# Kernel tuning notes

Hardware: AMD Instinct MI355X
Metric: run time of the kernel (lower is better)

The kernel has to match this reference:

```python
"""Hybrid decoder layer: parallel head groups (Hymba-style) of multi-head latent attention
(DeepSeek-V3 style, low-rank compressed KV + decoupled rotary key) and a chunked causal
gMLP spatial-gating unit. Each branch is widened Mamba-style with a SiLU gate path.
Both branches read the same input, come from one combined input projection, are
concatenated over head groups and go through one output projection. Post-norm with
DeepNorm residual scaling: x <- LayerNorm(alpha * x + sublayer(x)).

Inputs:  x (BATCH, SEQ, D_MODEL) float32, positions (BATCH, SEQ) int32, weights.
Output:  (BATCH, SEQ, D_MODEL).
"""
import math
import jax, jax.numpy as jnp
from jax import lax
import numpy as np

D_MODEL = 1024
BATCH = 4
SEQ = 8192
DEPTH = 1

D_MIX = D_MODEL
MLA_HEADS = 8
MLA_NOPE = 64
MLA_ROPE = 32
MLA_V = 64
MLA_WIDTH = MLA_HEADS * MLA_V
Q_LORA = 256
KV_LORA = 128
ROPE_THETA = 10000.0
Q_BLOCK = 128
CHUNK = 128
G_HEADS = 8
G_WIDTH = D_MIX - MLA_WIDTH
G_HEAD_DIM = G_WIDTH // G_HEADS
D_IN = Q_LORA + KV_LORA + MLA_ROPE + MLA_WIDTH + 3 * G_WIDTH
DN_ALPHA = (2.0 * DEPTH) ** 0.25
DN_BETA = (8.0 * DEPTH) ** -0.25
EPS = 1e-5


def _rmsnorm(x, g):
    xf = x.astype(jnp.float32)
    y = xf * lax.rsqrt(jnp.mean(xf * xf, axis=-1, keepdims=True) + EPS)
    return (y * g.astype(jnp.float32)).astype(x.dtype)


def _layernorm(x, g, b):
    xf = x.astype(jnp.float32)
    mu = jnp.mean(xf, axis=-1, keepdims=True)
    var = jnp.mean(jnp.square(xf - mu), axis=-1, keepdims=True)
    y = (xf - mu) * lax.rsqrt(var + EPS)
    return (y * g.astype(jnp.float32) + b.astype(jnp.float32)).astype(x.dtype)


def _rope(t, positions):
    half = MLA_ROPE // 2
    inv_freq = 1.0 / (ROPE_THETA ** (jnp.arange(half, dtype=jnp.float32) / half))
    ang = positions.astype(jnp.float32)[..., None] * inv_freq
    cos = jnp.cos(ang)[:, :, None, :].astype(t.dtype)
    sin = jnp.sin(ang)[:, :, None, :].astype(t.dtype)
    t1, t2 = t[..., :half], t[..., half:]
    return jnp.concatenate([t1 * cos - t2 * sin, t1 * sin + t2 * cos], axis=-1)


def _causal_attention(q, k, v):
    b, s, h, dqk = q.shape
    dv = v.shape[-1]
    nb = s // Q_BLOCK
    scale = 1.0 / math.sqrt(dqk)
    qb = q.reshape(b, nb, Q_BLOCK, h, dqk).transpose(1, 0, 2, 3, 4)
    kpos = jnp.arange(s)

    def one_block(args):
        qi, i = args
        sc = jnp.einsum('bqhd,bkhd->bhqk', qi, k).astype(jnp.float32) * scale
        qpos = i * Q_BLOCK + jnp.arange(Q_BLOCK)
        mask = kpos[None, :] <= qpos[:, None]
        sc = jnp.where(mask[None, None], sc, -jnp.inf)
        p = jax.nn.softmax(sc, axis=-1).astype(v.dtype)
        return jnp.einsum('bhqk,bkhd->bqhd', p, v)

    o = lax.map(one_block, (qb, jnp.arange(nb)))
    return o.transpose(1, 0, 2, 3, 4).reshape(b, s, h, dv)


def setup_inputs(seed: int = 0) -> dict:
    key = jax.random.key(seed)
    ks = jax.random.split(key, 16)
    f32 = jnp.float32
    x = jax.random.normal(ks[0], (BATCH, SEQ, D_MODEL), f32)
    positions = jnp.broadcast_to(jnp.arange(SEQ, dtype=jnp.int32)[None, :], (BATCH, SEQ))
    w_in = jax.random.normal(ks[1], (D_MODEL, D_IN), f32) * D_MODEL ** -0.5
    q_norm_g = 1.0 + 0.02 * jax.random.normal(ks[2], (Q_LORA,), f32)
    w_uq = jax.random.normal(ks[3], (Q_LORA, MLA_HEADS * (MLA_NOPE + MLA_ROPE)), f32) * Q_LORA ** -0.5
    kv_norm_g = 1.0 + 0.02 * jax.random.normal(ks[4], (KV_LORA,), f32)
    w_ukv = jax.random.normal(ks[5], (KV_LORA, MLA_HEADS * (MLA_NOPE + MLA_V)), f32) * KV_LORA ** -0.5
    sgu_norm_g = 1.0 + 0.02 * jax.random.normal(ks[6], (G_WIDTH,), f32)
    sgu_norm_b = 0.02 * jax.random.normal(ks[7], (G_WIDTH,), f32)
    w_spatial = jax.random.normal(ks[8], (G_HEADS, CHUNK, CHUNK), f32) * CHUNK ** -0.5
    b_spatial = 1.0 + 0.02 * jax.random.normal(ks[9], (G_HEADS, CHUNK), f32)
    w_out = jax.random.normal(ks[10], (D_MIX, D_MODEL), f32) * (D_MIX ** -0.5) * DN_BETA
    ln_g = 1.0 + 0.02 * jax.random.normal(ks[11], (D_MODEL,), f32)
    ln_b = 0.02 * jax.random.normal(ks[12], (D_MODEL,), f32)
    return {"x": x, "positions": positions, "w_in": w_in, "q_norm_g": q_norm_g,
            "w_uq": w_uq, "kv_norm_g": kv_norm_g, "w_ukv": w_ukv,
            "sgu_norm_g": sgu_norm_g, "sgu_norm_b": sgu_norm_b,
            "w_spatial": w_spatial, "b_spatial": b_spatial, "w_out": w_out,
            "ln_g": ln_g, "ln_b": ln_b}


def _hybrid_mixer(h, positions, w_in, q_norm_g, w_uq, kv_norm_g, w_ukv,
                  sgu_norm_g, sgu_norm_b, w_spatial, b_spatial, w_out):
    b, s, _ = h.shape
    proj = jnp.einsum('bsd,de->bse', h, w_in)
    splits = np.cumsum([Q_LORA, KV_LORA, MLA_ROPE, MLA_WIDTH, G_WIDTH, G_WIDTH]).tolist()
    c_q, c_kv, k_rope, z_a, u, v = jnp.split(proj, splits, axis=-1)[:6]
    z_b = proj[..., splits[-1]:]

    q = jnp.einsum('bsr,re->bse', _rmsnorm(c_q, q_norm_g), w_uq)
    q = q.reshape(b, s, MLA_HEADS, MLA_NOPE + MLA_ROPE)
    q_nope, q_rope = q[..., :MLA_NOPE], _rope(q[..., MLA_NOPE:], positions)
    kv = jnp.einsum('bsr,re->bse', _rmsnorm(c_kv, kv_norm_g), w_ukv)
    kv = kv.reshape(b, s, MLA_HEADS, MLA_NOPE + MLA_V)
    k_nope, val = kv[..., :MLA_NOPE], kv[..., MLA_NOPE:]
    k_r = jnp.broadcast_to(_rope(k_rope[:, :, None, :], positions), (b, s, MLA_HEADS, MLA_ROPE))
    qf = jnp.concatenate([q_nope, q_rope], axis=-1)
    kf = jnp.concatenate([k_nope, k_r], axis=-1)
    attn = _causal_attention(qf, kf, val).reshape(b, s, MLA_WIDTH)
    out_a = attn * jax.nn.silu(z_a)

    u = jax.nn.gelu(u, approximate=False)
    v = _layernorm(jax.nn.gelu(v, approximate=False), sgu_norm_g, sgu_norm_b)
    nc = s // CHUNK
    vc = v.reshape(b, nc, CHUNK, G_HEADS, G_HEAD_DIM)
    causal = jnp.tril(jnp.ones((CHUNK, CHUNK), dtype=bool))
    w_s = jnp.where(causal[None], w_spatial, 0.0).astype(v.dtype)
    sv = jnp.einsum('hts,bcshd->bcthd', w_s, vc) + b_spatial.T[None, None, :, :, None]
    sgu = u * sv.reshape(b, s, G_WIDTH)
    out_b = sgu * jax.nn.silu(z_b)

    merged = jnp.concatenate([out_a, out_b], axis=-1)
    return jnp.einsum('bse,ed->bsd', merged, w_out)


def reference(x, positions, w_in, q_norm_g, w_uq, kv_norm_g, w_ukv,
              sgu_norm_g, sgu_norm_b, w_spatial, b_spatial, w_out, ln_g, ln_b):
    h = x
    for _ in range(DEPTH):
        y = _hybrid_mixer(h, positions, w_in, q_norm_g, w_uq, kv_norm_g, w_ukv,
                          sgu_norm_g, sgu_norm_b, w_spatial, b_spatial, w_out)
        h = _layernorm(DN_ALPHA * h + y, ln_g, ln_b)
    return h
```

## Files before the change

### kernel.hip

```cpp
#include <hip/hip_runtime.h>
#include <hip/hip_cooperative_groups.h>
#include <cstdio>
#include <cstdint>
namespace cg = cooperative_groups;
namespace pg8 {
#define PG8_LAS __attribute__((address_space(3)))
typedef unsigned short bf16_t;
typedef short bf16x8 __attribute__((ext_vector_type(8)));
typedef float f32x4 __attribute__((ext_vector_type(4)));
typedef unsigned u32x4 __attribute__((ext_vector_type(4)));
constexpr int BM = 256, BK = 64, HALF = 128, HTB = HALF * BK * 2  , STAGE_BYTES = 8 * HTB, NXCD = 8, WGM = 8;

__host__ __device__ __forceinline__ int lds_byte(int r, int c) { const int st = (r >> 4) * 2 + (c >> 5), rr = r & 15, cc = c & 31, ob = rr * 64 + cc * 2; return st * 1024 + (ob ^ (((ob >> 9) & 1) << 5)); }
__host__ __device__ __forceinline__ void stage_rc(int b, int& R, int& C) { const int st = b / 1024, sb = b % 1024, swz = sb ^ (((sb >> 9) & 1) << 5); R = (st >> 1) * 16 + swz / 64; C = (st & 1) * 32 + (swz % 64) / 2; }
__host__ __device__ __forceinline__ int perm32(int rho) { const int n = rho >> 4, i = rho & 15; return 8 * (i >> 2) + 4 * n + (i & 3); }

struct Unit { int pm, pn; };
struct Gemm { const bf16_t* A; const bf16_t* Bt; int M, N, K; };

struct StaticOrder {
    int nM, nN, nwg, G, c;
    __host__ __device__ void init(int M, int N, int G_, int c_) { nM = M / BM; nN = N / BM; nwg = nM * nN; G = G_; c = c_; }
    __host__ __device__ bool next(int i, Unit& u) const {
        const long L = (long)i * G + c; if (L >= nwg) return false;
        int wgid = (int)L; { const int q = nwg / NXCD, r = nwg % NXCD, xcd = wgid % NXCD, off = wgid / NXCD; wgid = (xcd < r ? xcd * (q + 1) : r * (q + 1) + (xcd - r) * q) + off; }
        const int nig = WGM * nN, gid = wgid / nig, fm = gid * WGM, gsz = (nM - fm) < WGM ? (nM - fm) : WGM;
        u.pm = fm + ((wgid % nig) % gsz); u.pn = (wgid % nig) / gsz; return true;
    }
    __device__ __forceinline__ void a_ready(const Unit&) const {}
    __device__ __forceinline__ void done(const Unit&) const {}
};

__device__ __forceinline__ unsigned cvt_pk_bf16(float lo, float hi) { unsigned r; asm volatile("v_cvt_pk_bf16_f32 %0, %1, %2" : "=v"(r) : "v"(lo), "v"(hi)); return r; }
typedef float f32x2 __attribute__((ext_vector_type(2)));
__device__ __forceinline__ f32x2 gelu_pk(f32x2 v) {
    const f32x2 av = __builtin_elementwise_abs(v), d = av * 0.2316418882f + 1.0f;
    f32x2 t; t.x = __builtin_amdgcn_rcpf(d.x); t.y = __builtin_amdgcn_rcpf(d.y);
    f32x2 q = t * 0.5307027145f + (-0.7265760135f); q = q * t + 0.7107068705f; q = q * t + (-0.142248368f); q = q * t + 0.127414796f; q = q * t;
    const f32x2 s = (v * v) * (-0.72134752044f);
    f32x2 e; e.x = __builtin_amdgcn_exp2f(s.x); e.y = __builtin_amdgcn_exp2f(s.y);
    const f32x2 m = v * (q * e), r = v - m;
    f32x2 o; o.x = v.x < 0.f ? m.x : r.x; o.y = v.y < 0.f ? m.y : r.y; return o;
}

template <int ACT  > struct EpiBf16 {
    static constexpr bool PERM = true, AFTER_DRAIN = false; static_assert(ACT == 0 || ACT == 1, "EpiBf16: ACT is 0 (none) or 1 (gelu_pk)");
    bf16_t* O; int ldc; const float* bias; int split_cols; size_t split_stride; float scale0;
    __device__ __forceinline__ void operator()(const f32x4 (&acc)[2][2][4][2], const Unit& u, int wr, int wc, int fr, int fq) const {
        const int row0 = u.pm * BM + wr * 64 + fr; int colt = u.pn * BM; bf16_t* base = O;
        float sc = 1.f; if (split_cols) { const int t = colt / split_cols; base += (size_t)t * split_stride; colt -= t * split_cols; if (t == 0) sc = scale0; }
        const int col0 = colt + wc * 32 + 8 * fq, bcol0 = u.pn * BM + wc * 32 + 8 * fq;
        f32x4 bv[2][2];
#pragma unroll
        for (int bj = 0; bj < 2; ++bj)
#pragma unroll
            for (int n = 0; n < 2; ++n) bv[bj][n] = bias ? *(const f32x4*)(bias + bcol0 + bj * HALF + 4 * n) : (f32x4){0.f, 0.f, 0.f, 0.f};
#pragma unroll
        for (int ai = 0; ai < 2; ++ai)
#pragma unroll
            for (int m = 0; m < 4; ++m) { bf16_t* rowp = base + (size_t)(row0 + ai * HALF + m * 16) * ldc + col0;
#pragma unroll
                for (int bj = 0; bj < 2; ++bj) { f32x4 v0 = acc[ai][bj][m][0] + bv[bj][0], v1 = acc[ai][bj][m][1] + bv[bj][1];
                    if (ACT == 1) { f32x2 a = gelu_pk((f32x2){v0[0], v0[1]}), b = gelu_pk((f32x2){v0[2], v0[3]}), c = gelu_pk((f32x2){v1[0], v1[1]}), d = gelu_pk((f32x2){v1[2], v1[3]});
                        v0 = (f32x4){a.x, a.y, b.x, b.y}; v1 = (f32x4){c.x, c.y, d.x, d.y}; }
                    v0 = v0 * sc; v1 = v1 * sc; u32x4 w; w.x = cvt_pk_bf16(v0[0], v0[1]); w.y = cvt_pk_bf16(v0[2], v0[3]); w.z = cvt_pk_bf16(v1[0], v1[1]); w.w = cvt_pk_bf16(v1[2], v1[3]);
                    *(u32x4*)(rowp + bj * HALF) = w; } }
    }
};
template <class Epi, class Sched, bool ALIGN_EPI = false, bool SP2 = false>
__device__ __forceinline__ void gemm_phase(PG8_LAS unsigned char* lds, const Gemm g, const Sched& S, const Epi& E) {
    int tid_ = threadIdx.x; asm volatile("" : "+v"(tid_));
    const int tid = tid_, wid = __builtin_amdgcn_readfirstlane(tid >> 6), lane = tid & 63, wr = wid >> 2, wc = wid & 3, fr = lane & 15, fq = lane >> 4;
    const int K = g.K, nt = K / BK;
    unsigned voffA[2], voffB[2];
#pragma unroll
    for (int i = 0; i < 2; ++i) { int R, C; stage_rc(tid * 16 + i * 8192, R, C); const int Rb = Epi::PERM ? ((R & ~31) + perm32(R & 31)) : R;
        voffA[i] = (unsigned)(R * K + C) * 2u; voffB[i] = (unsigned)(Rb * K + C) * 2u; }
    const size_t kstep = (size_t)(BK * 2);
    const size_t hstep = (size_t)HALF * K * 2;
    const size_t tstep = 2 * hstep;
    const unsigned ldsw = (unsigned)wid * 1024u;
    const int aoff = lds_byte(wr * 64 + fr, fq * 8), boff = lds_byte(wc * 32 + fr, fq * 8);
#define PG8_SA(b, h) (((b) * 2 + (h)) * HTB)
#define PG8_SB(b, h) ((4 + (b) * 2 + (h)) * HTB)
#define PG8_STAGE(bufoff, gbase, voff) do { _Pragma("unroll") for (int _i = 0; _i < 2; ++_i) \
        __builtin_amdgcn_global_load_lds((const unsigned*)((const char*)(gbase) + (voff)[_i]), (PG8_LAS unsigned*)(lds + (bufoff) + ldsw + _i * 8192), 16, 0, 0); } while (0)
#define PG8_LDA(dst, b, h) do { _Pragma("unroll") for (int m = 0; m < 4; ++m) _Pragma("unroll") for (int k = 0; k < 2; ++k) dst[m][k] = *(const PG8_LAS bf16x8*)(lds + PG8_SA(b, h) + aoff + m * 2048 + k * 1024); } while (0)
#define PG8_LDB(dst, b, h) do { _Pragma("unroll") for (int n = 0; n < 2; ++n) _Pragma("unroll") for (int k = 0; k < 2; ++k) dst[n][k] = *(const PG8_LAS bf16x8*)(lds + PG8_SB(b, h) + boff + n * 2048 + k * 1024); } while (0)
#define PG8_MMA(ai, bj, At, Bt) do { __builtin_amdgcn_s_setprio(1); _Pragma("unroll") for (int m = 0; m < 4; ++m) _Pragma("unroll") for (int n = 0; n < 2; ++n) _Pragma("unroll") for (int k = 0; k < 2; ++k) \
        acc[ai][bj][m][n] = __builtin_amdgcn_mfma_f32_16x16x32_bf16(Bt[n][k], At[m][k], acc[ai][bj][m][n], 0, 0, 0); __builtin_amdgcn_s_setprio(0); } while (0)
#define PG8_WAIT_V(n) asm volatile("s_waitcnt vmcnt(" #n ")" ::: "memory")
#define PG8_WAIT_L(n) asm volatile("s_waitcnt lgkmcnt(" #n ")" ::: "memory")
#define PG8_BAR __builtin_amdgcn_s_barrier()
#define PG8_SCHED __builtin_amdgcn_sched_barrier(0)
    Unit cur, nxt; int ui = 0;
    if (!S.next(0, cur)) return;
    f32x4 acc[2][2][4][2];
#pragma unroll
    for (int a = 0; a < 2; ++a)
#pragma unroll
        for (int b = 0; b < 2; ++b)
#pragma unroll
            for (int m = 0; m < 4; ++m)
#pragma unroll
                for (int n = 0; n < 2; ++n) acc[a][b][m][n] = (f32x4){0.f, 0.f, 0.f, 0.f};
    bf16x8 At[4][2], B0[2][2], B1[2][2];
    const char* cA = (const char*)g.A + (size_t)cur.pm * tstep; const char* cB = (const char*)g.Bt + (size_t)cur.pn * tstep;
    S.a_ready(cur);
    if constexpr (SP2) {
        PG8_STAGE(PG8_SB(0, 0), cB, voffB); PG8_STAGE(PG8_SB(0, 1), cB + hstep, voffB); PG8_STAGE(PG8_SA(0, 0), cA, voffA); PG8_STAGE(PG8_SA(0, 1), cA + hstep, voffA);
        if (wr == 1) PG8_BAR;
        PG8_WAIT_V(2); PG8_BAR;
        PG8_STAGE(PG8_SB(1, 0), cB + kstep, voffB); PG8_STAGE(PG8_SA(1, 0), cA + kstep, voffA); PG8_STAGE(PG8_SB(1, 1), cB + hstep + kstep, voffB);
        PG8_WAIT_V(6); PG8_BAR;
    } else {
        PG8_STAGE(PG8_SB(0, 0), cB, voffB); PG8_STAGE(PG8_SA(0, 0), cA, voffA); PG8_STAGE(PG8_SB(0, 1), cB + hstep, voffB); PG8_STAGE(PG8_SA(0, 1), cA + hstep, voffA);
        if (wr == 1) PG8_BAR;
        PG8_WAIT_V(4); PG8_BAR;
        PG8_STAGE(PG8_SB(1, 0), cB + kstep, voffB); PG8_STAGE(PG8_SA(1, 0), cA + kstep, voffA); PG8_STAGE(PG8_SB(1, 1), cB + hstep + kstep, voffB);
        PG8_WAIT_V(6); PG8_BAR;
    }
    for (;;) {
        const bool has_next = S.next(ui + 1, nxt);
        const char* nA = has_next ? (const char*)g.A + (size_t)nxt.pm * tstep : cA; const char* nB = has_next ? (const char*)g.Bt + (size_t)nxt.pn * tstep : cB;
        for (int t = 0; t < nt; t += 2) {
            const bool last = (t == nt - 2);
            const char* a1 = cA + (size_t)(t + 1) * kstep;
            const char* a2 = last ? nA : cA + (size_t)(t + 2) * kstep; const char* b2 = last ? nB : cB + (size_t)(t + 2) * kstep;
            const char* a3 = a2 + kstep; const char* b3 = b2 + kstep;
            if (last && has_next) S.a_ready(nxt);
            if constexpr (SP2) {
            PG8_LDB(B0, 0, 0); PG8_LDB(B1, 0, 1); PG8_SCHED; PG8_LDA(At, 0, 0); PG8_STAGE(PG8_SA(1, 1), a1 + hstep, voffA);
            PG8_WAIT_V(8); PG8_WAIT_L(0); PG8_BAR; PG8_MMA(0, 0, At, B0); PG8_MMA(0, 1, At, B1); PG8_BAR; PG8_SCHED;
            PG8_LDA(At, 0, 1); PG8_STAGE(PG8_SB(0, 0), b2, voffB); PG8_STAGE(PG8_SB(0, 1), b2 + hstep, voffB); PG8_STAGE(PG8_SA(0, 0), a2, voffA);
            PG8_WAIT_V(8); PG8_WAIT_L(0); PG8_BAR; PG8_MMA(1, 0, At, B0); PG8_MMA(1, 1, At, B1); PG8_BAR; PG8_SCHED;
            PG8_LDB(B0, 1, 0); PG8_LDB(B1, 1, 1); PG8_SCHED; PG8_LDA(At, 1, 0); PG8_STAGE(PG8_SA(0, 1), a2 + hstep, voffA);
            PG8_WAIT_V(8); PG8_WAIT_L(0); PG8_BAR; PG8_MMA(0, 0, At, B0); PG8_MMA(0, 1, At, B1); PG8_BAR; PG8_SCHED;
            PG8_LDA(At, 1, 1); PG8_STAGE(PG8_SB(1, 0), b3, voffB); PG8_STAGE(PG8_SB(1, 1), b3 + hstep, voffB); PG8_STAGE(PG8_SA(1, 0), a3, voffA);
            PG8_WAIT_V(8); PG8_WAIT_L(0); PG8_BAR; PG8_MMA(1, 0, At, B0); PG8_MMA(1, 1, At, B1); PG8_BAR; PG8_SCHED;
            } else {
            PG8_LDB(B0, 0, 0); PG8_SCHED; PG8_LDA(At, 0, 0); PG8_STAGE(PG8_SA(1, 1), a1 + hstep, voffA);
            PG8_WAIT_L(8); PG8_BAR; PG8_WAIT_L(0); PG8_MMA(0, 0, At, B0); PG8_BAR; PG8_SCHED;
            PG8_LDB(B1, 0, 1); PG8_STAGE(PG8_SB(0, 0), b2, voffB);
            PG8_BAR; PG8_WAIT_L(0); PG8_MMA(0, 1, At, B1); PG8_BAR;
            PG8_LDA(At, 0, 1); PG8_STAGE(PG8_SA(0, 0), a2, voffA);
            PG8_BAR; PG8_WAIT_L(0); PG8_MMA(1, 0, At, B0); PG8_BAR; PG8_SCHED;
            PG8_STAGE(PG8_SB(0, 1), b2 + hstep, voffB);
            PG8_WAIT_V(6); PG8_BAR; PG8_MMA(1, 1, At, B1); PG8_BAR;
            PG8_LDB(B0, 1, 0); PG8_SCHED; PG8_LDA(At, 1, 0); PG8_STAGE(PG8_SA(0, 1), a2 + hstep, voffA);
            PG8_WAIT_L(8); PG8_BAR; PG8_WAIT_L(0); PG8_MMA(0, 0, At, B0); PG8_BAR; PG8_SCHED;
            PG8_LDB(B1, 1, 1); PG8_STAGE(PG8_SB(1, 0), b3, voffB);
            PG8_BAR; PG8_WAIT_L(0); PG8_MMA(0, 1, At, B1); PG8_BAR;
            PG8_LDA(At, 1, 1); PG8_STAGE(PG8_SA(1, 0), a3, voffA);
            PG8_BAR; PG8_WAIT_L(0); PG8_MMA(1, 0, At, B0); PG8_BAR; PG8_SCHED;
            PG8_STAGE(PG8_SB(1, 1), b3 + hstep, voffB);
            PG8_WAIT_V(6); PG8_BAR; PG8_MMA(1, 1, At, B1); PG8_BAR;
            }
        }
        if constexpr (ALIGN_EPI) { if (wr == 0) PG8_BAR; }
        if constexpr (!Epi::AFTER_DRAIN) { E(acc, cur, wr, wc, fr, fq); S.done(cur); }
        if (!has_next) break;
#pragma unroll
        for (int a = 0; a < 2; ++a)
#pragma unroll
            for (int b = 0; b < 2; ++b)
#pragma unroll
                for (int m = 0; m < 4; ++m)
#pragma unroll
                    for (int n = 0; n < 2; ++n) acc[a][b][m][n] = (f32x4){0.f, 0.f, 0.f, 0.f};
        cur = nxt; cA = nA; cB = nB; ++ui;
        if constexpr (ALIGN_EPI) { if (wr == 1) PG8_BAR; }
    }
    PG8_WAIT_V(0);
    if constexpr (!ALIGN_EPI) { if (wr == 0) PG8_BAR; }
    PG8_BAR;
    if constexpr (Epi::AFTER_DRAIN) { E.fused(acc, cur, wr, wc, fr, fq, lds, wid, lane); S.done(cur); }
#undef PG8_SA
#undef PG8_SB
#undef PG8_STAGE
#undef PG8_LDA
#undef PG8_LDB
#undef PG8_MMA
#undef PG8_WAIT_V
#undef PG8_WAIT_L
#undef PG8_BAR
#undef PG8_SCHED
}
}
#ifndef MK_SPLIT
#define MK_SPLIT 0
#endif
namespace mk {
#define LAS __attribute__((address_space(3)))
typedef unsigned short bf16_t;
typedef short bf16x8 __attribute__((ext_vector_type(8)));
typedef short s16x4 __attribute__((ext_vector_type(4)));
typedef float f32x4 __attribute__((ext_vector_type(4)));
typedef float f32x2 __attribute__((ext_vector_type(2)));
typedef float f32x16 __attribute__((ext_vector_type(16)));
typedef unsigned u32x4 __attribute__((ext_vector_type(4)));
typedef unsigned u32x2 __attribute__((ext_vector_type(2)));
using pg8::Unit;

constexpr int BATCH = 4, SEQ = 8192, DM = 1024, T = BATCH * SEQ, NH = 8;
constexpr int D_IN = 2464, N_IN = 2560;
constexpr float EPS = 1e-5f;
constexpr float DN_ALPHA = 1.189207115002721f;
constexpr float QSCALE = 0.10206207261596575f * 1.4426950408889634f;
constexpr int NWAVES = 8, NTHREADS = 512;

constexpr size_t MiB = 1u << 20;
constexpr size_t WS_WIN = 2 * MiB, WS_WUQ = 8 * MiB, WS_WUKV = 9 * MiB, WS_WOUT = 10 * MiB, WS_WSP = 12 * MiB;
constexpr size_t WS_SSQQ = 13 * MiB, WS_SSQKV = 13 * MiB + 512 * 1024, WS_VSTAT = 14 * MiB;
constexpr size_t WS_XB = 32 * MiB, WS_CQ = 96 * MiB, WS_CKV = 112 * MiB, WS_KR = 120 * MiB;
constexpr size_t WS_SZA = 128 * MiB, WS_GU = 160 * MiB, WS_GV = 192 * MiB, WS_SZB = 224 * MiB;
constexpr size_t WS_QN = 256 * MiB, WS_QR = 288 * MiB, WS_KN = 304 * MiB, WS_VV = 336 * MiB, WS_MG = 368 * MiB, WS_END = 432 * MiB;

constexpr size_t WS_BAR = 0, BAR_BYTES = 16384;
constexpr int LDS_MISC = 131072 + 320;
constexpr int LDS_BYTES = 147456;

__device__ const float INVF[16] = {1.0f, 0.5623413324356079f, 0.3162277638912201f, 0.17782793939113617f, 0.10000000149011612f, 0.05623412877321243f,
    0.03162277862429619f, 0.017782794311642647f, 0.009999999776482582f, 0.005623413249850273f, 0.003162277862429619f, 0.0017782794311642647f,
    0.0010000000474974513f, 0.000562341301701963f, 0.0003162277862429619f, 0.00017782794020604342f};

__device__ __forceinline__ unsigned cvt2(float lo, float hi) { return pg8::cvt_pk_bf16(lo, hi); }
__device__ __forceinline__ u32x4 pack8(const f32x4 a, const f32x4 b) { u32x4 w; w.x = cvt2(a[0], a[1]); w.y = cvt2(a[2], a[3]); w.z = cvt2(b[0], b[1]); w.w = cvt2(b[2], b[3]); return w; }
__device__ __forceinline__ u32x2 pack4(const f32x4 a) { u32x2 w; w.x = cvt2(a[0], a[1]); w.y = cvt2(a[2], a[3]); return w; }
__device__ __forceinline__ float bf_lo(unsigned u) { return __uint_as_float(u << 16); }
__device__ __forceinline__ float bf_hi(unsigned u) { return __uint_as_float(u & 0xffff0000u); }
__device__ __forceinline__ f32x4 unpack4(const u32x2 w) { return (f32x4){bf_lo(w.x), bf_hi(w.x), bf_lo(w.y), bf_hi(w.y)}; }
__device__ __forceinline__ float silu_f(float x) { return x / (1.f + __expf(-x)); }
__device__ __forceinline__ f32x4 silu4(const f32x4 v) { return (f32x4){silu_f(v[0]), silu_f(v[1]), silu_f(v[2]), silu_f(v[3])}; }
__device__ __forceinline__ f32x4 gelu4(const f32x4 v) { const f32x2 a = pg8::gelu_pk((f32x2){v[0], v[1]}), b = pg8::gelu_pk((f32x2){v[2], v[3]}); return (f32x4){a.x, a.y, b.x, b.y}; }
__device__ __forceinline__ float sum4(const f32x4 v) { return (v[0] + v[1]) + (v[2] + v[3]); }
__device__ __forceinline__ float ssq4(const f32x4 v) { return (v[0] * v[0] + v[1] * v[1]) + (v[2] * v[2] + v[3] * v[3]); }
__device__ __forceinline__ float quad_sum(float s) { s += __shfl_xor(s, 16); s += __shfl_xor(s, 32); return s; }
__device__ __forceinline__ float wave_sum(float v) {
#pragma unroll
    for (int o = 1; o < 64; o <<= 1) v += __shfl_xor(v, o);
    return v;
}
__device__ __forceinline__ void rope4(const f32x4 t1, const f32x4 t2, int pos, int fq, f32x4& o1, f32x4& o2) {
    const float pf = (float)pos;
#pragma unroll
    for (int e = 0; e < 4; ++e) {
        const float ang = pf * INVF[4 * fq + e];
        const double x = (double)ang * 0.15915494309189535;
        const float fr = (float)(x - __builtin_rint(x));
        const float s = __builtin_amdgcn_sinf(fr), c = __builtin_amdgcn_cosf(fr);
        o1[e] = t1[e] * c - t2[e] * s; o2[e] = t1[e] * s + t2[e] * c;
    }
}

struct EpiInProj {
    static constexpr bool PERM = true, AFTER_DRAIN = false;
    bf16_t *CQ, *CKV, *KR, *ACT; float *SSQQ, *SSQKV, *VSTAT; const int* pos;
    __device__ __forceinline__ void operator()(const f32x4 (&acc)[2][2][4][2], const Unit& u, int wr, int wc, int fr, int fq) const {
        asm volatile("" : "+v"(fr), "+v"(fq));
        const int pn = u.pn, row0 = u.pm * 256 + wr * 64 + fr, cw = wc * 32 + 8 * fq;
        if (pn == 0) {
#pragma unroll
            for (int ai = 0; ai < 2; ++ai)
#pragma unroll
                for (int m = 0; m < 4; ++m) { const size_t row = row0 + ai * 128 + m * 16; float ss = 0.f;
#pragma unroll
                    for (int bj = 0; bj < 2; ++bj) { const f32x4 v0 = acc[ai][bj][m][0], v1 = acc[ai][bj][m][1]; ss += ssq4(v0) + ssq4(v1);
                        *(u32x4*)(CQ + row * 256 + bj * 128 + cw) = pack8(v0, v1); }
                    ss = quad_sum(ss); if (fq == 0) SSQQ[row * 4 + wc] = ss; }
        } else if (pn == 1) {
#pragma unroll
            for (int ai = 0; ai < 2; ++ai)
#pragma unroll
                for (int m = 0; m < 4; ++m) { const size_t row = row0 + ai * 128 + m * 16;
                    const f32x4 v0 = acc[ai][0][m][0], v1 = acc[ai][0][m][1]; float ss = ssq4(v0) + ssq4(v1);
                    *(u32x4*)(CKV + row * 128 + cw) = pack8(v0, v1);
                    ss = quad_sum(ss); if (fq == 0) SSQKV[row * 4 + wc] = ss;
                    if (wc == 0) { f32x4 o1, o2; rope4(acc[ai][1][m][0], acc[ai][1][m][1], pos[row], fq, o1, o2);
                        *(u32x2*)(KR + row * 32 + 4 * fq) = pack4(o1); *(u32x2*)(KR + row * 32 + 16 + 4 * fq) = pack4(o2); } }
        } else {
            const int seg = (pn - 2) >> 1, half = (pn - 2) & 1;
            bf16_t* dst = ACT + (size_t)seg * (16u << 20);
            const bool is_gelu = (seg == 1 || seg == 2);
#pragma unroll
            for (int ai = 0; ai < 2; ++ai)
#pragma unroll
                for (int m = 0; m < 4; ++m) { const size_t row = row0 + ai * 128 + m * 16; float s1 = 0.f, s2 = 0.f;
#pragma unroll
                    for (int bj = 0; bj < 2; ++bj) { f32x4 v0 = acc[ai][bj][m][0], v1 = acc[ai][bj][m][1];
                        if (is_gelu) { v0 = gelu4(v0); v1 = gelu4(v1); } else { v0 = silu4(v0); v1 = silu4(v1); }
                        s1 += sum4(v0) + sum4(v1); s2 += ssq4(v0) + ssq4(v1);
                        *(u32x4*)(dst + row * 512 + half * 256 + bj * 128 + cw) = pack8(v0, v1); }
                    if (seg == 2) { s1 = quad_sum(s1); s2 = quad_sum(s2); if (fq == 0) *(f32x2*)(VSTAT + (row * 8 + half * 4 + wc) * 2) = (f32x2){s1, s2}; } }
        }
    }
};
struct EpiQUp {
    static constexpr bool PERM = true, AFTER_DRAIN = false;
    bf16_t *QN, *QR; const float* SSQQ; const int* pos;
    __device__ __forceinline__ void operator()(const f32x4 (&acc)[2][2][4][2], const Unit& u, int wr, int wc, int fr, int fq) const {
        asm volatile("" : "+v"(fr), "+v"(fq));
        const int pn = u.pn, row0 = u.pm * 256 + wr * 64 + fr, cw = wc * 32 + 8 * fq;
#pragma unroll
        for (int ai = 0; ai < 2; ++ai)
#pragma unroll
            for (int m = 0; m < 4; ++m) { const size_t row = row0 + ai * 128 + m * 16;
                const f32x4 sq = *(const f32x4*)(SSQQ + row * 4);
                const float sc = QSCALE / sqrtf(sum4(sq) * (1.f / 256.f) + EPS);
                if (pn < 2) {
#pragma unroll
                    for (int bj = 0; bj < 2; ++bj) *(u32x4*)(QN + row * 512 + pn * 256 + bj * 128 + cw) = pack8(acc[ai][bj][m][0] * sc, acc[ai][bj][m][1] * sc);
                } else { const int p = pos[row];
#pragma unroll
                    for (int bj = 0; bj < 2; ++bj) { const int head = bj * 4 + wc; f32x4 o1, o2; rope4(acc[ai][bj][m][0] * sc, acc[ai][bj][m][1] * sc, p, fq, o1, o2);
                        *(u32x2*)(QR + row * 256 + head * 32 + 4 * fq) = pack4(o1); *(u32x2*)(QR + row * 256 + head * 32 + 16 + 4 * fq) = pack4(o2); asm volatile("" ::: "memory"); } }
                asm volatile("" ::: "memory");
            }
    }
};
struct EpiKVUp {
    static constexpr bool PERM = true, AFTER_DRAIN = false;
    bf16_t *KN; const float* SSQKV;
    __device__ __forceinline__ void operator()(const f32x4 (&acc)[2][2][4][2], const Unit& u, int wr, int wc, int fr, int fq) const {
        asm volatile("" : "+v"(fr), "+v"(fq));
        const int pn = u.pn, row0 = u.pm * 256 + wr * 64 + fr, cw = wc * 32 + 8 * fq;
        bf16_t* dst = KN + (size_t)(pn >> 1) * (16u << 20) + (pn & 1) * 256;
#pragma unroll
        for (int ai = 0; ai < 2; ++ai)
#pragma unroll
            for (int m = 0; m < 4; ++m) { const size_t row = row0 + ai * 128 + m * 16;
                const f32x4 sq = *(const f32x4*)(SSQKV + row * 4);
                const float sc = 1.f / sqrtf(sum4(sq) * (1.f / 128.f) + EPS);
#pragma unroll
                for (int bj = 0; bj < 2; ++bj) *(u32x4*)(dst + row * 512 + bj * 128 + cw) = pack8(acc[ai][bj][m][0] * sc, acc[ai][bj][m][1] * sc); }
    }
};
struct EpiOut {
    static constexpr bool PERM = true, AFTER_DRAIN = false;
    const float* x; float* out;
    __device__ __forceinline__ void operator()(const f32x4 (&acc)[2][2][4][2], const Unit& u, int wr, int wc, int fr, int fq) const {
        asm volatile("" : "+v"(fr), "+v"(fq));
        const int row0 = u.pm * 256 + wr * 64 + fr, col0 = u.pn * 256 + wc * 32 + 8 * fq;
#pragma unroll
        for (int ai = 0; ai < 2; ++ai)
#pragma unroll
            for (int m = 0; m < 4; ++m) { const size_t off = (size_t)(row0 + ai * 128 + m * 16) * DM + col0;
#pragma unroll
                for (int bj = 0; bj < 2; ++bj) { const f32x4 x0 = *(const f32x4*)(x + off + bj * 128), x1 = *(const f32x4*)(x + off + bj * 128 + 4);
                    *(f32x4*)(out + off + bj * 128) = x0 * DN_ALPHA + acc[ai][bj][m][0]; *(f32x4*)(out + off + bj * 128 + 4) = x1 * DN_ALPHA + acc[ai][bj][m][1]; } }
    }
};

__device__ __forceinline__ int rope_perm(int pp) { const int fq = pp >> 3, j = pp & 7; return (j < 4) ? 4 * fq + j : 16 + 4 * fq + (j - 4); }
__device__ __forceinline__ int src_col(int kind, int n) {
    if (kind == 0) {
        if (n < 384) return n; if (n < 416) return 384 + rope_perm(n - 384); if (n < 512) return -1; return n - 96;
    } else if (kind == 1) {
        if (n < 512) return (n >> 6) * 96 + (n & 63); const int p = n - 512; return (p >> 5) * 96 + 64 + rope_perm(p & 31);
    } else if (kind == 2) {
        if (n < 512) return (n >> 6) * 128 + (n & 63); const int p = n - 512; return (p >> 6) * 128 + 64 + (p & 63);
    }
    return n;
}
__device__ __forceinline__ void transpose_item(const float* W, int K, int Nsrc, int Ndst, bf16_t* WT, int kind, const float* kscale, LAS float* scr, int item, int lane) {
    const int nblk = Ndst / 32, kb = item / nblk, nb = item % nblk, k0 = 64 * kb, n0 = 32 * nb;
    const int sc = src_col(kind, n0 + (lane & 31));
#pragma unroll 8
    for (int i = 0; i < 32; ++i) { const int kk = 2 * i + (lane >> 5); float v = 0.f;
        if (sc >= 0) { v = W[(size_t)(k0 + kk) * Nsrc + sc]; if (kscale) v *= kscale[k0 + kk]; }
        scr[kk * 33 + (lane & 31)] = v; }
    asm volatile("s_waitcnt lgkmcnt(0)" ::: "memory");
    const int c = lane & 7;
#pragma unroll
    for (int j = 0; j < 4; ++j) { const int n = (lane >> 3) + 8 * j; const LAS float* s = scr + (8 * c) * 33 + n;
        u32x4 o; o.x = cvt2(s[0 * 33], s[1 * 33]); o.y = cvt2(s[2 * 33], s[3 * 33]); o.z = cvt2(s[4 * 33], s[5 * 33]); o.w = cvt2(s[6 * 33], s[7 * 33]);
        *(u32x4*)(WT + (size_t)(n0 + n) * K + k0 + 8 * c) = o; }
    asm volatile("s_waitcnt lgkmcnt(0)" ::: "memory");
}

__device__ __forceinline__ int crow(int r, int hi) { return (r & 3) + 8 * (r >> 2) + 4 * hi; }
__device__ __forceinline__ s16x4 vtr(const LAS unsigned char* p) { typedef short v4i16_t __attribute__((ext_vector_type(4)));
    return __builtin_bit_cast(s16x4, __builtin_amdgcn_ds_read_tr16_b64_v4i16((LAS v4i16_t*)p)); }
constexpr int ATT_KSLOT = 12288, ATT_VSLOT = 8192, ATT_VOFF = 2 * ATT_KSLOT;
struct AttT { const bf16_t *QN, *QR, *KN, *KR, *VV, *SZA; bf16_t* MG; };

__device__ __forceinline__ void attn_unit(int b, int h, int qb, const AttT& A, LAS unsigned char* lds) {
    int tid_ = threadIdx.x; asm volatile("" : "+v"(tid_));
    const int tid = tid_, lane = tid & 63, r32 = lane & 31, hi = lane >> 5;
    const int wid = __builtin_amdgcn_readfirstlane(tid >> 6);
    const size_t rowbase = (size_t)b * SEQ; const int q0 = qb * 256;
    const size_t qrow = rowbase + q0 + wid * 32 + r32;
    bf16x8 qf[6];
#pragma unroll
    for (int d0 = 0; d0 < 4; ++d0) qf[d0] = *(const bf16x8*)(A.QN + qrow * 512 + h * 64 + d0 * 16 + hi * 8);
#pragma unroll
    for (int d0 = 0; d0 < 2; ++d0) qf[4 + d0] = *(const bf16x8*)(A.QR + qrow * 256 + h * 32 + d0 * 16 + hi * 8);
    const int NT = (q0 + 256) / 64, tl = (q0 + wid * 32) >> 6;
    const bf16_t* kn_src = A.KN + (rowbase + lane) * 512 + h * 64 + wid * 8;
    const bf16_t* kr_src = A.KR + (rowbase + lane) * 32 + (wid & 3) * 8;
    const bf16_t* v_src = A.VV + (rowbase + (wid & 3) * 16 + (lane >> 2)) * 512 + h * 64 + (wid >> 2) * 32 + (lane & 3) * 8;
    const int kn_dst = wid * 1024 + lane * 16, kr_dst = (8 + (wid & 3)) * 1024 + lane * 16, v_dst = ATT_VOFF + wid * 1024 + lane * 16;
    u32x4 rk0, rk1 = (u32x4){0u, 0u, 0u, 0u}, rv;
#define ATT_LOAD(t) do { rk0 = *(const u32x4*)(kn_src + (size_t)(t) * 64 * 512); if (wid < 4) rk1 = *(const u32x4*)(kr_src + (size_t)(t) * 64 * 32); rv = *(const u32x4*)(v_src + (size_t)(t) * 64 * 512); } while (0)
#define ATT_STORE(buf) do { *(LAS u32x4*)(lds + (buf) * ATT_KSLOT + kn_dst) = rk0; if (wid < 4) *(LAS u32x4*)(lds + (buf) * ATT_KSLOT + kr_dst) = rk1; *(LAS u32x4*)(lds + (buf) * ATT_VSLOT + v_dst) = rv; } while (0)
    ATT_LOAD(0); ATT_STORE(0);
    __syncthreads();
    float m_run = -INFINITY, l_run = 0.f;
    f32x16 o0, o1;
#pragma unroll
    for (int r = 0; r < 16; ++r) { o0[r] = 0.f; o1[r] = 0.f; }
    const int kfb = hi * 1024 + r32 * 16;
    const int vfb = ATT_VOFF + (4 * hi + ((lane & 15) >> 2)) * 64 + ((lane >> 4) & 1) * 32 + (lane & 3) * 8;
    for (int t = 0; t < NT; ++t) {
        const int cur = t & 1;
        if (t + 1 < NT) ATT_LOAD(t + 1);
        if (t <= tl) {
            const LAS unsigned char* kb = lds + cur * ATT_KSLOT + kfb;
            f32x16 p0, p1;
#pragma unroll
            for (int r = 0; r < 16; ++r) { p0[r] = 0.f; p1[r] = 0.f; }
#pragma unroll
            for (int d0 = 0; d0 < 6; ++d0) {
                const bf16x8 k0 = *(const LAS bf16x8*)(kb + d0 * 2048), k1 = *(const LAS bf16x8*)(kb + d0 * 2048 + 512);
                p0 = __builtin_amdgcn_mfma_f32_32x32x16_bf16(k0, qf[d0], p0, 0, 0, 0);
                p1 = __builtin_amdgcn_mfma_f32_32x32x16_bf16(k1, qf[d0], p1, 0, 0, 0);
            }
            if (t == tl) {
                const int qrel = q0 + wid * 32 + r32 - 64 * t;
#pragma unroll
                for (int r = 0; r < 16; ++r) { const int kv = crow(r, hi); if (kv > qrel) p0[r] = -INFINITY; if (kv + 32 > qrel) p1[r] = -INFINITY; }
            }
            float mx = fmaxf(p0[0], p1[0]);
#pragma unroll
            for (int r = 1; r < 16; ++r) mx = fmaxf(mx, fmaxf(p0[r], p1[r]));
            mx = fmaxf(mx, __shfl_xor(mx, 32));
            const float m_new = fmaxf(m_run, mx);
            const float alpha = __builtin_amdgcn_exp2f(m_run - m_new);
            float ls = 0.f;
#pragma unroll
            for (int r = 0; r < 16; ++r) { p0[r] = __builtin_amdgcn_exp2f(p0[r] - m_new); p1[r] = __builtin_amdgcn_exp2f(p1[r] - m_new); ls += p0[r] + p1[r]; }
            l_run = l_run * alpha + ls; m_run = m_new;
            if (__any(alpha != 1.f)) {
#pragma unroll
                for (int r = 0; r < 16; ++r) { o0[r] *= alpha; o1[r] *= alpha; }
            }
            bf16x8 pf[4];
            { u32x4 w;
              w.x = cvt2(p0[0], p0[1]); w.y = cvt2(p0[2], p0[3]); w.z = cvt2(p0[4], p0[5]); w.w = cvt2(p0[6], p0[7]); pf[0] = __builtin_bit_cast(bf16x8, w);
              w.x = cvt2(p0[8], p0[9]); w.y = cvt2(p0[10], p0[11]); w.z = cvt2(p0[12], p0[13]); w.w = cvt2(p0[14], p0[15]); pf[1] = __builtin_bit_cast(bf16x8, w);
              w.x = cvt2(p1[0], p1[1]); w.y = cvt2(p1[2], p1[3]); w.z = cvt2(p1[4], p1[5]); w.w = cvt2(p1[6], p1[7]); pf[2] = __builtin_bit_cast(bf16x8, w);
              w.x = cvt2(p1[8], p1[9]); w.y = cvt2(p1[10], p1[11]); w.z = cvt2(p1[12], p1[13]); w.w = cvt2(p1[14], p1[15]); pf[3] = __builtin_bit_cast(bf16x8, w); }
            const LAS unsigned char* vb = lds + cur * ATT_VSLOT + vfb;
#pragma unroll
            for (int ks = 0; ks < 4; ++ks) {
                const s16x4 a0 = vtr(vb + ks * 1024), a1 = vtr(vb + ks * 1024 + 512), b0 = vtr(vb + 4096 + ks * 1024), b1 = vtr(vb + 4096 + ks * 1024 + 512);
                const bf16x8 va = (bf16x8){a0[0], a0[1], a0[2], a0[3], a1[0], a1[1], a1[2], a1[3]}, vbq = (bf16x8){b0[0], b0[1], b0[2], b0[3], b1[0], b1[1], b1[2], b1[3]};
                o0 = __builtin_amdgcn_mfma_f32_32x32x16_bf16(va, pf[ks], o0, 0, 0, 0);
                o1 = __builtin_amdgcn_mfma_f32_32x32x16_bf16(vbq, pf[ks], o1, 0, 0, 0);
            }
        }
        if (t + 1 < NT) ATT_STORE(cur ^ 1);
        __syncthreads();
    }
#undef ATT_LOAD
#undef ATT_STORE
    const float inv = 1.f / (l_run + __shfl_xor(l_run, 32));
    const bf16_t* zrow = A.SZA + qrow * 512 + h * 64; bf16_t* orow = A.MG + qrow * 1024 + h * 64;
#pragma unroll
    for (int j = 0; j < 4; ++j) { const int d = 8 * j + 4 * hi;
        const f32x4 z0 = unpack4(*(const u32x2*)(zrow + d)), z1 = unpack4(*(const u32x2*)(zrow + 32 + d));
        const f32x4 a = (f32x4){o0[4 * j], o0[4 * j + 1], o0[4 * j + 2], o0[4 * j + 3]} * inv * z0, c = (f32x4){o1[4 * j], o1[4 * j + 1], o1[4 * j + 2], o1[4 * j + 3]} * inv * z1;
        *(u32x2*)(orow + d) = pack4(a); *(u32x2*)(orow + 32 + d) = pack4(c); }
}

struct SguT { const bf16_t *GV, *GU, *SZB, *WSP; const float *VSTAT, *g, *bta, *bsp; bf16_t* MG; };
__device__ __forceinline__ void sgu_unit(int chunk, int h, const SguT& S, LAS unsigned char* lds) {
    int tid_ = threadIdx.x; asm volatile("" : "+v"(tid_));
    const int tid = tid_, lane = tid & 63, r32 = lane & 31, hi = lane >> 5;
    const int wid = __builtin_amdgcn_readfirstlane(tid >> 6);
    const size_t row0 = (size_t)chunk * 128;
    {
        const int s = tid >> 2, ch = tid & 3; const size_t row = row0 + s;
        const f32x4* st = (const f32x4*)(S.VSTAT + row * 16);
        const f32x4 a = st[0], b = st[1], c = st[2], d = st[3];
        const float s1 = (a[0] + a[2]) + (b[0] + b[2]) + (c[0] + c[2]) + (d[0] + d[2]), s2 = (a[1] + a[3]) + (b[1] + b[3]) + (c[1] + c[3]) + (d[1] + d[3]);
        const float mean = s1 * (1.f / 512.f), var = fmaxf(s2 * (1.f / 512.f) - mean * mean, 0.f), rstd = 1.f / sqrtf(var + EPS);
#pragma unroll
        for (int dh = 0; dh < 2; ++dh) { const int c0 = h * 64 + dh * 32 + ch * 8;
            const u32x4 raw = *(const u32x4*)(S.GV + row * 512 + c0);
            const f32x4 g0 = *(const f32x4*)(S.g + c0), g1 = *(const f32x4*)(S.g + c0 + 4), b0 = *(const f32x4*)(S.bta + c0), b1 = *(const f32x4*)(S.bta + c0 + 4);
            f32x4 v0 = (f32x4){bf_lo(raw.x), bf_hi(raw.x), bf_lo(raw.y), bf_hi(raw.y)}, v1 = (f32x4){bf_lo(raw.z), bf_hi(raw.z), bf_lo(raw.w), bf_hi(raw.w)};
            v0 = (v0 - mean) * rstd * g0 + b0; v1 = (v1 - mean) * rstd * g1 + b1;
            *(LAS u32x4*)(lds + dh * 8192 + s * 64 + ch * 16) = pack8(v0, v1); }
    }
    __syncthreads();
    const int db = wid & 1, tb = wid >> 1, t = 32 * tb + r32, nks = 2 * tb + 2;
    f32x16 acc;
#pragma unroll
    for (int r = 0; r < 16; ++r) acc[r] = 0.f;
    const LAS unsigned char* vb = lds + db * 8192 + (8 * hi + ((lane & 15) >> 2)) * 64 + ((lane >> 4) & 1) * 32 + (lane & 3) * 8;
    const bf16_t* wrow = S.WSP + ((size_t)h * 128 + t) * 128 + 8 * hi;
    for (int ks = 0; ks < nks; ++ks) {
        const s16x4 a0 = vtr(vb + ks * 1024), a1 = vtr(vb + ks * 1024 + 256);
        const bf16x8 va = (bf16x8){a0[0], a0[1], a0[2], a0[3], a1[0], a1[1], a1[2], a1[3]};
        const bf16x8 wf = *(const bf16x8*)(wrow + 16 * ks);
        acc = __builtin_amdgcn_mfma_f32_32x32x16_bf16(va, wf, acc, 0, 0, 0);
    }
    const float bias = S.bsp[h * 128 + t];
    const size_t row = row0 + t; const int cbase = h * 64 + 32 * db;
#pragma unroll
    for (int j = 0; j < 4; ++j) { const int c = cbase + 8 * j + 4 * hi;
        const f32x4 gu = unpack4(*(const u32x2*)(S.GU + row * 512 + c)), zb = unpack4(*(const u32x2*)(S.SZB + row * 512 + c));
        const f32x4 sv = (f32x4){acc[4 * j], acc[4 * j + 1], acc[4 * j + 2], acc[4 * j + 3]} + bias;
        *(u32x2*)(S.MG + row * 1024 + 512 + c) = pack4(sv * gu * zb); }
    __syncthreads();
}

#define XB_TMO      128
#define XB_XCNT(j)  (256  + 64 * (j))
#define XB_XSUB(j)  (1280 + 64 * (j))
#define XB_XGEN(j)  (2304 + 64 * (j))
#define XB_TOP      3328
#define XB_TOPGEN   3392
#define XCD_BAR_WORDS 3456
#define XB_SPIN_CAP (1u << 18)

__device__ __forceinline__ unsigned xb_ld(unsigned* p)              { return __hip_atomic_load(p, __ATOMIC_RELAXED, __HIP_MEMORY_SCOPE_AGENT); }
__device__ __forceinline__ unsigned xb_add(unsigned* p, unsigned v) { return __hip_atomic_fetch_add(p, v, __ATOMIC_RELAXED, __HIP_MEMORY_SCOPE_AGENT); }
__device__ __forceinline__ unsigned xb_xcc_id() { return (unsigned)__builtin_amdgcn_s_getreg((3 << 11) | 20) & 0xFu; }
#define XB_SPIN(cond, bar) do { unsigned _sp = 0; while (cond) { __builtin_amdgcn_s_sleep(1); \
    if ((++_sp & 255u) == 0u) { if (xb_ld(&(bar)[XB_TMO])) break; if (_sp > XB_SPIN_CAP) { atomicAdd(&(bar)[XB_TMO], 1u); break; } } } } while (0)

struct XcdBarrier {
    unsigned* bar; unsigned x;
    volatile LAS unsigned* st;
};

__device__ __forceinline__ XcdBarrier xcd_barrier_post(unsigned* bar, volatile LAS unsigned* st) {
    XcdBarrier b; b.bar = bar; b.x = xb_xcc_id(); b.st = st;
    if (threadIdx.x == 0) (void)xb_add(&bar[XB_XCNT(b.x)], 1u);
    return b;
}
__device__ __forceinline__ void xcd_barrier_complete(unsigned* bar, unsigned x, unsigned& nloc, unsigned& nx) {
    const unsigned G = gridDim.x * gridDim.y * gridDim.z;
    unsigned sum, cnt, mine, sp = 0u;
    for (;;) {
        sum = 0u; cnt = 0u; mine = 0u;
#pragma unroll
        for (unsigned j = 0; j < 16; ++j) { const unsigned c = xb_ld(&bar[XB_XCNT(j)]); sum += c; cnt += (c > 0u) ? 1u : 0u; mine = (j == x) ? c : mine; }
        if (sum == G) break;
        __builtin_amdgcn_s_sleep(1);
        if ((++sp & 255u) == 0u) { if (xb_ld(&bar[XB_TMO])) break; if (sp > XB_SPIN_CAP) { atomicAdd(&bar[XB_TMO], 1u); break; } }
    }
    nloc = mine > 0u ? mine : 1u; nx = cnt > 0u ? cnt : 1u;
}

__device__ __forceinline__ void xcd_barrier(const XcdBarrier& b) {
    asm volatile("s_waitcnt vmcnt(0)" ::: "memory");
    __syncthreads();
    if (threadIdx.x == 0) {
        unsigned* bar = b.bar;
        __builtin_amdgcn_s_waitcnt(0);
        unsigned nloc = b.st[0], nx = b.st[1];
        if (nloc == 0u) { xcd_barrier_complete(bar, b.x, nloc, nx); b.st[0] = nloc; b.st[1] = nx; }
        const unsigned old = xb_add(&bar[XB_XSUB(b.x)], 1u);
        const unsigned gen = old / nloc;
        if (old + 1u == (gen + 1u) * nloc) {
            __builtin_amdgcn_fence(__ATOMIC_RELEASE, "agent");
            asm volatile("s_waitcnt vmcnt(0)" ::: "memory");
            const unsigned og = xb_add(&bar[XB_TOP], 1u);
            const unsigned tg = og / nx;
            if (og + 1u == (tg + 1u) * nx) xb_add(&bar[XB_TOPGEN], 1u);
            else XB_SPIN(xb_ld(&bar[XB_TOPGEN]) == tg, bar);
            __builtin_amdgcn_fence(__ATOMIC_ACQUIRE, "agent");
            xb_add(&bar[XB_XGEN(b.x)], 1u);
            asm volatile("s_waitcnt vmcnt(0)" ::: "memory");
        } else {
            XB_SPIN(xb_ld(&bar[XB_XGEN(b.x)]) == gen, bar);
            __builtin_amdgcn_fence(__ATOMIC_ACQUIRE, "agent");
            asm volatile("s_waitcnt vmcnt(0)" ::: "memory");
        }
    }
    __syncthreads();
}

struct Args { const float* in[14]; float* out; unsigned char* ws; int ph_lo, ph_hi; };
static_assert(WS_GU - WS_SZA == 32 * MiB && WS_GV - WS_GU == 32 * MiB && WS_SZB - WS_GV == 32 * MiB && WS_VV - WS_KN == 32 * MiB, "epilogue pointer arithmetic");
static_assert(sizeof(Args) == 14 * 8 + 8 + 8 + 8, "Args has no padding");

__global__ void __launch_bounds__(NTHREADS, 2) mk_fwd(Args args) {
    extern __shared__ __attribute__((aligned(16))) unsigned char lds_raw[];
    LAS unsigned char* lds = (LAS unsigned char*)lds_raw;
    if (threadIdx.x < 32) ((LAS unsigned*)(lds + 131072))[threadIdx.x + 64] = 0u;
    __syncthreads();
    XcdBarrier bar = xcd_barrier_post((unsigned*)(args.ws + WS_BAR), (volatile LAS unsigned*)(lds + LDS_MISC));
    if (args.ph_lo < 0) cg::this_grid().sync();
    const int G = gridDim.x, bx = blockIdx.x, vcu = (G % 8 == 0) ? (bx % 8) * (G / 8) + bx / 8 : bx;
    const int lo = args.ph_lo, hi = args.ph_hi;
    const float* x = args.in[0]; const int* pos = (const int*)args.in[1];
#define WSPTR(name, type, off) unsigned char* name##_b = args.ws; asm volatile("" : "+s"(name##_b)); type* name = (type*)(name##_b + (off))
#ifndef MK_REP
#define MK_REP 0
#endif
#define REP(k) for (int rep_ = 0; rep_ < 1 + ((MK_REP >> (k)) & 1); ++rep_)
#ifndef MK_PHASES
#define MK_PHASES 63
#endif
#define IN(k) (((MK_PHASES >> (k)) & 1) && lo <= (k) && (k) < hi)
#define SEAM(k) do { if (IN(k) && IN((k) + 1)) { xcd_barrier(bar); } } while (0)

    if (IN(0)) REP(0) {
        const float *w_in = args.in[2], *q_g = args.in[3], *w_uq = args.in[4], *kv_g = args.in[5], *w_ukv = args.in[6], *w_sp = args.in[9], *w_out = args.in[11];
        WSPTR(WIN, bf16_t, WS_WIN); bf16_t *WUQ = WIN + (WS_WUQ - WS_WIN) / 2, *WUKV = WIN + (WS_WUKV - WS_WIN) / 2, *WOUT = WIN + (WS_WOUT - WS_WIN) / 2, *WSP = WIN + (WS_WSP - WS_WIN) / 2, *XB = WIN + (WS_XB - WS_WIN) / 2;
        int tid = threadIdx.x; asm volatile("" : "+v"(tid)); const int lane = tid & 63, wave = __builtin_amdgcn_readfirstlane(tid >> 6);
        LAS float* scr = (LAS float*)(lds + wave * 16384);
        const int gw = vcu * NWAVES + wave, NGW = G * NWAVES;
        constexpr int I_IN = (DM / 64) * (N_IN / 32), I_UQ = (256 / 64) * (768 / 32), I_UKV = (128 / 64) * (1024 / 32), I_OUT = (DM / 64) * (DM / 32);
        for (int it = gw; it < I_IN + I_UQ + I_UKV + I_OUT; it += NGW) {
            int r = it;
            if (r < I_IN) { transpose_item(w_in, DM, D_IN, N_IN, WIN, 0, nullptr, scr, r, lane); continue; } r -= I_IN;
            if (r < I_UQ) { transpose_item(w_uq, 256, 768, 768, WUQ, 1, q_g, scr, r, lane); continue; } r -= I_UQ;
            if (r < I_UKV) { transpose_item(w_ukv, 128, 1024, 1024, WUKV, 2, kv_g, scr, r, lane); continue; } r -= I_UKV;
            transpose_item(w_out, DM, DM, DM, WOUT, 3, nullptr, scr, r, lane);
        }
        const int gt = vcu * NTHREADS + tid, NGT = G * NTHREADS;
        for (int i = gt; i < NH * 128 * 128 / 8; i += NGT) {
            const int e = i * 8, tt = (e >> 7) & 127, s0 = e & 127;
            const f32x4 a = *(const f32x4*)(w_sp + e), b = *(const f32x4*)(w_sp + e + 4); f32x4 a2, b2;
#pragma unroll
            for (int j = 0; j < 4; ++j) { a2[j] = (s0 + j <= tt) ? a[j] : 0.f; b2[j] = (s0 + 4 + j <= tt) ? b[j] : 0.f; }
            *(u32x4*)(WSP + e) = pack8(a2, b2);
        }
        for (int i = gt; i < T * DM / 8; i += NGT) {
            const f32x4 a = *(const f32x4*)(x + (size_t)i * 8), b = *(const f32x4*)(x + (size_t)i * 8 + 4);
            *(u32x4*)(XB + (size_t)i * 8) = pack8(a, b);
        }
    }
    SEAM(0);
    if (IN(1)) REP(1) {
        WSPTR(WIN, bf16_t, WS_WIN); bf16_t *XB = WIN + (WS_XB - WS_WIN) / 2, *CQ = WIN + (WS_CQ - WS_WIN) / 2, *CKV = WIN + (WS_CKV - WS_WIN) / 2, *KR = WIN + (WS_KR - WS_WIN) / 2, *SZA = WIN + (WS_SZA - WS_WIN) / 2;
        float *SSQQ = (float*)(WIN + (WS_SSQQ - WS_WIN) / 2), *SSQKV = (float*)(WIN + (WS_SSQKV - WS_WIN) / 2), *VSTAT = (float*)(WIN + (WS_VSTAT - WS_WIN) / 2);
        pg8::Gemm g{XB, WIN, T, N_IN, DM}; pg8::StaticOrder S; S.init(T, N_IN, G, bx);
        EpiInProj E{CQ, CKV, KR, SZA, SSQQ, SSQKV, VSTAT, pos};
        pg8::gemm_phase<EpiInProj, pg8::StaticOrder, true, true>(lds, g, S, E);
    }
    SEAM(1);
    if (IN(2)) REP(2) {
        WSPTR(WIN, bf16_t, WS_WIN); bf16_t *WUQ = WIN + (WS_WUQ - WS_WIN) / 2, *WUKV = WIN + (WS_WUKV - WS_WIN) / 2, *CQ = WIN + (WS_CQ - WS_WIN) / 2, *CKV = WIN + (WS_CKV - WS_WIN) / 2, *QN = WIN + (WS_QN - WS_WIN) / 2, *QR = WIN + (WS_QR - WS_WIN) / 2, *KN = WIN + (WS_KN - WS_WIN) / 2;
        float *SSQQ = (float*)(WIN + (WS_SSQQ - WS_WIN) / 2), *SSQKV = (float*)(WIN + (WS_SSQKV - WS_WIN) / 2);
        { pg8::Gemm g{CQ, WUQ, T, 768, 256}; pg8::StaticOrder S; S.init(T, 768, G, bx);
          EpiQUp E{QN, QR, SSQQ, pos};
          pg8::gemm_phase<EpiQUp, pg8::StaticOrder, true, true>(lds, g, S, E); }
        { pg8::Gemm g{CKV, WUKV, T, 1024, 128}; pg8::StaticOrder S; S.init(T, 1024, G, bx);
          EpiKVUp E{KN, SSQKV};
          pg8::gemm_phase<EpiKVUp, pg8::StaticOrder, true, true>(lds, g, S, E); }
    }
    SEAM(2);
    if (IN(3)) {
        const float *sgu_g = args.in[7], *sgu_b = args.in[8], *b_sp = args.in[10];
        WSPTR(WIN, bf16_t, WS_WIN); bf16_t *WSP = WIN + (WS_WSP - WS_WIN) / 2, *KR = WIN + (WS_KR - WS_WIN) / 2, *SZA = WIN + (WS_SZA - WS_WIN) / 2, *GU = WIN + (WS_GU - WS_WIN) / 2, *GV = WIN + (WS_GV - WS_WIN) / 2, *SZB = WIN + (WS_SZB - WS_WIN) / 2,
            *QN = WIN + (WS_QN - WS_WIN) / 2, *QR = WIN + (WS_QR - WS_WIN) / 2, *KN = WIN + (WS_KN - WS_WIN) / 2, *VV = WIN + (WS_VV - WS_WIN) / 2, *MG = WIN + (WS_MG - WS_WIN) / 2;
        float* VSTAT = (float*)(WIN + (WS_VSTAT - WS_WIN) / 2);
        const AttT A{QN, QR, KN, KR, VV, SZA, MG};
        REP(3) for (int idx = vcu; idx < BATCH * NH * 32; idx += G) {
            const int i = idx >> 8, v = idx & 255, bh = v >> 3, s = v & 7;
            const int qb = (i == 0) ? s : (i == 1) ? 15 - s : (i == 2) ? 16 + s : 31 - s;
            attn_unit(bh >> 3, bh & 7, qb, A, lds);
        }
        const SguT Sg{GV, GU, SZB, WSP, VSTAT, sgu_g, sgu_b, b_sp, MG};
        REP(6) for (int idx = vcu; idx < (T / 128) * NH; idx += G) sgu_unit(idx >> 3, idx & 7, Sg, lds);
    }
    SEAM(3);
    if (IN(4)) REP(4) {
        WSPTR(WIN, bf16_t, WS_WIN); bf16_t *WOUT = WIN + (WS_WOUT - WS_WIN) / 2, *MG = WIN + (WS_MG - WS_WIN) / 2;
        pg8::Gemm g{MG, WOUT, T, DM, DM}; pg8::StaticOrder S; S.init(T, DM, G, bx);
        EpiOut E{x, args.out};
        pg8::gemm_phase<EpiOut, pg8::StaticOrder, true, true>(lds, g, S, E);
    }
    SEAM(4);
    if (IN(5)) REP(5) {
        const float *ln_g = args.in[12], *ln_b = args.in[13];
        int tid = threadIdx.x; asm volatile("" : "+v"(tid)); const int lane = tid & 63, wave = __builtin_amdgcn_readfirstlane(tid >> 6);
        const int gw = vcu * NWAVES + wave, NGW = G * NWAVES;
        f32x4 gg[4], bb[4];
#pragma unroll
        for (int j = 0; j < 4; ++j) { gg[j] = *(const f32x4*)(ln_g + 4 * lane + 256 * j); bb[j] = *(const f32x4*)(ln_b + 4 * lane + 256 * j); }
        for (int m = gw; m < T; m += NGW) {
            f32x4* rowp = (f32x4*)(args.out + (size_t)m * DM) + lane;
            f32x4 v[4]; float s = 0.f;
#pragma unroll
            for (int j = 0; j < 4; ++j) { v[j] = rowp[64 * j]; s += sum4(v[j]); }
            const float mean = wave_sum(s) * (1.f / DM); float s2 = 0.f;
#pragma unroll
            for (int j = 0; j < 4; ++j) { v[j] = v[j] - mean; s2 += ssq4(v[j]); }
            const float rstd = 1.f / sqrtf(wave_sum(s2) * (1.f / DM) + EPS);
#pragma unroll
            for (int j = 0; j < 4; ++j) rowp[64 * j] = v[j] * rstd * gg[j] + bb[j];
        }
    }
#undef IN
#undef SEAM
}
}

extern "C" void kernel_launch(void* const* d_in, const int* in_sizes, int n_in, void* d_out, int out_size, void* d_ws, size_t ws_size, hipStream_t stream) {
    using namespace mk;
    static int grid = 0;
    if (grid == 0) {
        if (n_in != 14 || in_sizes[0] != T * DM || out_size != T * DM || ws_size < WS_END) {
            fprintf(stderr, "kernel_launch: unexpected problem (n_in %d, in0 %d, out %d, ws %zu)\n", n_in, n_in > 0 ? in_sizes[0] : -1, out_size, ws_size); grid = -1; return; }
        int dev = 0, cus = 0, per_cu = 0;
        if (hipGetDevice(&dev) != hipSuccess || hipDeviceGetAttribute(&cus, hipDeviceAttributeMultiprocessorCount, dev) != hipSuccess) { grid = -1; return; }
        if (hipFuncSetAttribute((const void*)mk_fwd, hipFuncAttributeMaxDynamicSharedMemorySize, LDS_BYTES) != hipSuccess) { fprintf(stderr, "kernel_launch: hipFuncSetAttribute failed\n"); grid = -1; return; }
        if (hipOccupancyMaxActiveBlocksPerMultiprocessor(&per_cu, (const void*)mk_fwd, NTHREADS, LDS_BYTES) != hipSuccess || per_cu < 1) {
            fprintf(stderr, "kernel_launch: occupancy query reports %d workgroups per CU\n", per_cu); (void)hipGetLastError(); grid = -1; return; }
        grid = cus;
    }
    if (grid < 0) return;
    if (hipMemsetAsync((char*)d_ws + WS_BAR, 0, BAR_BYTES, stream) != hipSuccess) { fprintf(stderr, "kernel_launch: memset failed\n"); return; }
    Args a{};
    for (int i = 0; i < 14; ++i) a.in[i] = (const float*)d_in[i];
    a.out = (float*)d_out; a.ws = (unsigned char*)d_ws;
#if MK_SPLIT
    for (int p = 0; p < 6; ++p) { a.ph_lo = p; a.ph_hi = p + 1; hipLaunchKernelGGL(mk_fwd, dim3(grid), dim3(NTHREADS), LDS_BYTES, stream, a); }
#else
    a.ph_lo = 0; a.ph_hi = 6;
    void* kargs[] = {&a};
    const hipError_t e = hipLaunchCooperativeKernel((const void*)mk_fwd, dim3(grid), dim3(NTHREADS), kargs, LDS_BYTES, stream);
    if (e != hipSuccess) fprintf(stderr, "kernel_launch: cooperative launch failed: %s (grid %d)\n", hipGetErrorString(e), grid);
#endif
}
```

Measured before the change: 1.039 ms.

## Use lazy softmax rescaling in attention and global address space pointers

Rewrites the attention inner loop to fold the running max offset into the QK MFMA accumulator init and rescale only when the tile max jumps by more than a threshold, removing per-tile exp/max rescaling work. K and V fragments are prefetched from LDS into registers ahead of the MFMAs with sched barriers, and cross-half reductions use permlane32_swap instead of shuffles. All global pointers are tagged with address_space(1) so the compiler emits global instead of flat loads and stores. The thresholded rescaling risks larger exp2 inputs and precision drift, and the register prefetch raises VGPR pressure.

```diff
diff --git a/kernel.hip b/kernel.hip
--- a/kernel.hip
+++ b/kernel.hip
@@ -192,6 +192,7 @@
 #endif
 namespace mk {
 #define LAS __attribute__((address_space(3)))
+#define GAS __attribute__((address_space(1)))
 typedef unsigned short bf16_t;
 typedef short bf16x8 __attribute__((ext_vector_type(8)));
 typedef short s16x4 __attribute__((ext_vector_type(4)));
@@ -255,7 +256,7 @@
 
 struct EpiInProj {
     static constexpr bool PERM = true, AFTER_DRAIN = false;
-    bf16_t *CQ, *CKV, *KR, *ACT; float *SSQQ, *SSQKV, *VSTAT; const int* pos;
+    bf16_t *CQ, *CKV, *KR, *ACT; GAS float *SSQQ, *SSQKV, *VSTAT; const GAS int* pos;
     __device__ __forceinline__ void operator()(const f32x4 (&acc)[2][2][4][2], const Unit& u, int wr, int wc, int fr, int fq) const {
         asm volatile("" : "+v"(fr), "+v"(fq));
         const int pn = u.pn, row0 = u.pm * 256 + wr * 64 + fr, cw = wc * 32 + 8 * fq;
@@ -266,7 +267,7 @@
                 for (int m = 0; m < 4; ++m) { const size_t row = row0 + ai * 128 + m * 16; float ss = 0.f;
 #pragma unroll
                     for (int bj = 0; bj < 2; ++bj) { const f32x4 v0 = acc[ai][bj][m][0], v1 = acc[ai][bj][m][1]; ss += ssq4(v0) + ssq4(v1);
-                        *(u32x4*)(CQ + row * 256 + bj * 128 + cw) = pack8(v0, v1); }
+                        *(GAS u32x4*)(CQ + row * 256 + bj * 128 + cw) = pack8(v0, v1); }
                     ss = quad_sum(ss); if (fq == 0) SSQQ[row * 4 + wc] = ss; }
         } else if (pn == 1) {
 #pragma unroll
@@ -274,10 +275,10 @@
 #pragma unroll
                 for (int m = 0; m < 4; ++m) { const size_t row = row0 + ai * 128 + m * 16;
                     const f32x4 v0 = acc[ai][0][m][0], v1 = acc[ai][0][m][1]; float ss = ssq4(v0) + ssq4(v1);
-                    *(u32x4*)(CKV + row * 128 + cw) = pack8(v0, v1);
+                    *(GAS u32x4*)(CKV + row * 128 + cw) = pack8(v0, v1);
                     ss = quad_sum(ss); if (fq == 0) SSQKV[row * 4 + wc] = ss;
                     if (wc == 0) { f32x4 o1, o2; rope4(acc[ai][1][m][0], acc[ai][1][m][1], pos[row], fq, o1, o2);
-                        *(u32x2*)(KR + row * 32 + 4 * fq) = pack4(o1); *(u32x2*)(KR + row * 32 + 16 + 4 * fq) = pack4(o2); } }
+                        *(GAS u32x2*)(KR + row * 32 + 4 * fq) = pack4(o1); *(GAS u32x2*)(KR + row * 32 + 16 + 4 * fq) = pack4(o2); } }
         } else {
             const int seg = (pn - 2) >> 1, half = (pn - 2) & 1;
             bf16_t* dst = ACT + (size_t)seg * (16u << 20);
@@ -290,14 +291,14 @@
                     for (int bj = 0; bj < 2; ++bj) { f32x4 v0 = acc[ai][bj][m][0], v1 = acc[ai][bj][m][1];
                         if (is_gelu) { v0 = gelu4(v0); v1 = gelu4(v1); } else { v0 = silu4(v0); v1 = silu4(v1); }
                         s1 += sum4(v0) + sum4(v1); s2 += ssq4(v0) + ssq4(v1);
-                        *(u32x4*)(dst + row * 512 + half * 256 + bj * 128 + cw) = pack8(v0, v1); }
-                    if (seg == 2) { s1 = quad_sum(s1); s2 = quad_sum(s2); if (fq == 0) *(f32x2*)(VSTAT + (row * 8 + half * 4 + wc) * 2) = (f32x2){s1, s2}; } }
+                        *(GAS u32x4*)(dst + row * 512 + half * 256 + bj * 128 + cw) = pack8(v0, v1); }
+                    if (seg == 2) { s1 = quad_sum(s1); s2 = quad_sum(s2); if (fq == 0) *(GAS f32x2*)(VSTAT + (row * 8 + half * 4 + wc) * 2) = (f32x2){s1, s2}; } }
         }
     }
 };
 struct EpiQUp {
     static constexpr bool PERM = true, AFTER_DRAIN = false;
-    bf16_t *QN, *QR; const float* SSQQ; const int* pos;
+    bf16_t *QN, *QR; const GAS float* SSQQ; const GAS int* pos;
     __device__ __forceinline__ void operator()(const f32x4 (&acc)[2][2][4][2], const Unit& u, int wr, int wc, int fr, int fq) const {
         asm volatile("" : "+v"(fr), "+v"(fq));
         const int pn = u.pn, row0 = u.pm * 256 + wr * 64 + fr, cw = wc * 32 + 8 * fq;
@@ -305,22 +306,22 @@
         for (int ai = 0; ai < 2; ++ai)
 #pragma unroll
             for (int m = 0; m < 4; ++m) { const size_t row = row0 + ai * 128 + m * 16;
-                const f32x4 sq = *(const f32x4*)(SSQQ + row * 4);
+                const f32x4 sq = *(const GAS f32x4*)(SSQQ + row * 4);
                 const float sc = QSCALE / sqrtf(sum4(sq) * (1.f / 256.f) + EPS);
                 if (pn < 2) {
 #pragma unroll
-                    for (int bj = 0; bj < 2; ++bj) *(u32x4*)(QN + row * 512 + pn * 256 + bj * 128 + cw) = pack8(acc[ai][bj][m][0] * sc, acc[ai][bj][m][1] * sc);
+                    for (int bj = 0; bj < 2; ++bj) *(GAS u32x4*)(QN + row * 512 + pn * 256 + bj * 128 + cw) = pack8(acc[ai][bj][m][0] * sc, acc[ai][bj][m][1] * sc);
                 } else { const int p = pos[row];
 #pragma unroll
                     for (int bj = 0; bj < 2; ++bj) { const int head = bj * 4 + wc; f32x4 o1, o2; rope4(acc[ai][bj][m][0] * sc, acc[ai][bj][m][1] * sc, p, fq, o1, o2);
-                        *(u32x2*)(QR + row * 256 + head * 32 + 4 * fq) = pack4(o1); *(u32x2*)(QR + row * 256 + head * 32 + 16 + 4 * fq) = pack4(o2); asm volatile("" ::: "memory"); } }
+                        *(GAS u32x2*)(QR + row * 256 + head * 32 + 4 * fq) = pack4(o1); *(GAS u32x2*)(QR + row * 256 + head * 32 + 16 + 4 * fq) = pack4(o2); asm volatile("" ::: "memory"); } }
                 asm volatile("" ::: "memory");
             }
     }
 };
 struct EpiKVUp {
     static constexpr bool PERM = true, AFTER_DRAIN = false;
-    bf16_t *KN; const float* SSQKV;
+    bf16_t *KN; const GAS float* SSQKV;
     __device__ __forceinline__ void operator()(const f32x4 (&acc)[2][2][4][2], const Unit& u, int wr, int wc, int fr, int fq) const {
         asm volatile("" : "+v"(fr), "+v"(fq));
         const int pn = u.pn, row0 = u.pm * 256 + wr * 64 + fr, cw = wc * 32 + 8 * fq;
@@ -329,10 +330,10 @@
         for (int ai = 0; ai < 2; ++ai)
 #pragma unroll
             for (int m = 0; m < 4; ++m) { const size_t row = row0 + ai * 128 + m * 16;
-                const f32x4 sq = *(const f32x4*)(SSQKV + row * 4);
+                const f32x4 sq = *(const GAS f32x4*)(SSQKV + row * 4);
                 const float sc = 1.f / sqrtf(sum4(sq) * (1.f / 128.f) + EPS);
 #pragma unroll
-                for (int bj = 0; bj < 2; ++bj) *(u32x4*)(dst + row * 512 + bj * 128 + cw) = pack8(acc[ai][bj][m][0] * sc, acc[ai][bj][m][1] * sc); }
+                for (int bj = 0; bj < 2; ++bj) *(GAS u32x4*)(dst + row * 512 + bj * 128 + cw) = pack8(acc[ai][bj][m][0] * sc, acc[ai][bj][m][1] * sc); }
     }
 };
 struct EpiOut {
@@ -346,8 +347,8 @@
 #pragma unroll
             for (int m = 0; m < 4; ++m) { const size_t off = (size_t)(row0 + ai * 128 + m * 16) * DM + col0;
 #pragma unroll
-                for (int bj = 0; bj < 2; ++bj) { const f32x4 x0 = *(const f32x4*)(x + off + bj * 128), x1 = *(const f32x4*)(x + off + bj * 128 + 4);
-                    *(f32x4*)(out + off + bj * 128) = x0 * DN_ALPHA + acc[ai][bj][m][0]; *(f32x4*)(out + off + bj * 128 + 4) = x1 * DN_ALPHA + acc[ai][bj][m][1]; } }
+                for (int bj = 0; bj < 2; ++bj) { const f32x4 x0 = *(const GAS f32x4*)(x + off + bj * 128), x1 = *(const GAS f32x4*)(x + off + bj * 128 + 4);
+                    *(GAS f32x4*)(out + off + bj * 128) = x0 * DN_ALPHA + acc[ai][bj][m][0]; *(GAS f32x4*)(out + off + bj * 128 + 4) = x1 * DN_ALPHA + acc[ai][bj][m][1]; } }
     }
 };
 
@@ -362,7 +363,7 @@
     }
     return n;
 }
-__device__ __forceinline__ void transpose_item(const float* W, int K, int Nsrc, int Ndst, bf16_t* WT, int kind, const float* kscale, LAS float* scr, int item, int lane) {
+__device__ __forceinline__ void transpose_item(const GAS float* W, int K, int Nsrc, int Ndst, bf16_t* WT, int kind, const GAS float* kscale, LAS float* scr, int item, int lane) {
     const int nblk = Ndst / 32, kb = item / nblk, nb = item % nblk, k0 = 64 * kb, n0 = 32 * nb;
     const int sc = src_col(kind, n0 + (lane & 31));
 #pragma unroll 8
@@ -374,7 +375,7 @@
 #pragma unroll
     for (int j = 0; j < 4; ++j) { const int n = (lane >> 3) + 8 * j; const LAS float* s = scr + (8 * c) * 33 + n;
         u32x4 o; o.x = cvt2(s[0 * 33], s[1 * 33]); o.y = cvt2(s[2 * 33], s[3 * 33]); o.z = cvt2(s[4 * 33], s[5 * 33]); o.w = cvt2(s[6 * 33], s[7 * 33]);
-        *(u32x4*)(WT + (size_t)(n0 + n) * K + k0 + 8 * c) = o; }
+        *(GAS u32x4*)(WT + (size_t)(n0 + n) * K + k0 + 8 * c) = o; }
     asm volatile("s_waitcnt lgkmcnt(0)" ::: "memory");
 }
 
@@ -392,23 +393,23 @@
     const size_t qrow = rowbase + q0 + wid * 32 + r32;
     bf16x8 qf[6];
 #pragma unroll
-    for (int d0 = 0; d0 < 4; ++d0) qf[d0] = *(const bf16x8*)(A.QN + qrow * 512 + h * 64 + d0 * 16 + hi * 8);
-#pragma unroll
-    for (int d0 = 0; d0 < 2; ++d0) qf[4 + d0] = *(const bf16x8*)(A.QR + qrow * 256 + h * 32 + d0 * 16 + hi * 8);
+    for (int d0 = 0; d0 < 4; ++d0) qf[d0] = *(const GAS bf16x8*)(A.QN + qrow * 512 + h * 64 + d0 * 16 + hi * 8);
+#pragma unroll
+    for (int d0 = 0; d0 < 2; ++d0) qf[4 + d0] = *(const GAS bf16x8*)(A.QR + qrow * 256 + h * 32 + d0 * 16 + hi * 8);
     const int NT = (q0 + 256) / 64, tl = (q0 + wid * 32) >> 6;
     const bf16_t* kn_src = A.KN + (rowbase + lane) * 512 + h * 64 + wid * 8;
     const bf16_t* kr_src = A.KR + (rowbase + lane) * 32 + (wid & 3) * 8;
     const bf16_t* v_src = A.VV + (rowbase + (wid & 3) * 16 + (lane >> 2)) * 512 + h * 64 + (wid >> 2) * 32 + (lane & 3) * 8;
     const int kn_dst = wid * 1024 + lane * 16, kr_dst = (8 + (wid & 3)) * 1024 + lane * 16, v_dst = ATT_VOFF + wid * 1024 + lane * 16;
     u32x4 rk0, rk1 = (u32x4){0u, 0u, 0u, 0u}, rv;
-#define ATT_LOAD(t) do { rk0 = *(const u32x4*)(kn_src + (size_t)(t) * 64 * 512); if (wid < 4) rk1 = *(const u32x4*)(kr_src + (size_t)(t) * 64 * 32); rv = *(const u32x4*)(v_src + (size_t)(t) * 64 * 512); } while (0)
+#define ATT_LOAD(t) do { rk0 = *(const GAS u32x4*)(kn_src + (size_t)(t) * 64 * 512); if (wid < 4) rk1 = *(const GAS u32x4*)(kr_src + (size_t)(t) * 64 * 32); rv = *(const GAS u32x4*)(v_src + (size_t)(t) * 64 * 512); } while (0)
 #define ATT_STORE(buf) do { *(LAS u32x4*)(lds + (buf) * ATT_KSLOT + kn_dst) = rk0; if (wid < 4) *(LAS u32x4*)(lds + (buf) * ATT_KSLOT + kr_dst) = rk1; *(LAS u32x4*)(lds + (buf) * ATT_VSLOT + v_dst) = rv; } while (0)
     ATT_LOAD(0); ATT_STORE(0);
     __syncthreads();
-    float m_run = -INFINITY, l_run = 0.f;
-    f32x16 o0, o1;
-#pragma unroll
-    for (int r = 0; r < 16; ++r) { o0[r] = 0.f; o1[r] = 0.f; }
+    float mref = 0.f, l_run = 0.f;
+    f32x16 o0, o1, negm;
+#pragma unroll
+    for (int r = 0; r < 16; ++r) { o0[r] = 0.f; o1[r] = 0.f; negm[r] = 0.f; }
     const int kfb = hi * 1024 + r32 * 16;
     const int vfb = ATT_VOFF + (4 * hi + ((lane & 15) >> 2)) * 64 + ((lane >> 4) & 1) * 32 + (lane & 3) * 8;
     for (int t = 0; t < NT; ++t) {
@@ -416,45 +417,57 @@
         if (t + 1 < NT) ATT_LOAD(t + 1);
         if (t <= tl) {
             const LAS unsigned char* kb = lds + cur * ATT_KSLOT + kfb;
-            f32x16 p0, p1;
-#pragma unroll
-            for (int r = 0; r < 16; ++r) { p0[r] = 0.f; p1[r] = 0.f; }
-#pragma unroll
-            for (int d0 = 0; d0 < 6; ++d0) {
-                const bf16x8 k0 = *(const LAS bf16x8*)(kb + d0 * 2048), k1 = *(const LAS bf16x8*)(kb + d0 * 2048 + 512);
-                p0 = __builtin_amdgcn_mfma_f32_32x32x16_bf16(k0, qf[d0], p0, 0, 0, 0);
-                p1 = __builtin_amdgcn_mfma_f32_32x32x16_bf16(k1, qf[d0], p1, 0, 0, 0);
+            const LAS unsigned char* vb = lds + cur * ATT_VSLOT + vfb;
+            bf16x8 kf[12];
+#pragma unroll
+            for (int d0 = 0; d0 < 6; ++d0) { kf[2 * d0] = *(const LAS bf16x8*)(kb + d0 * 2048); kf[2 * d0 + 1] = *(const LAS bf16x8*)(kb + d0 * 2048 + 512); }
+            __builtin_amdgcn_sched_barrier(0);
+            f32x16 p0 = __builtin_amdgcn_mfma_f32_32x32x16_bf16(kf[0], qf[0], negm, 0, 0, 0), p1 = __builtin_amdgcn_mfma_f32_32x32x16_bf16(kf[1], qf[0], negm, 0, 0, 0);
+#pragma unroll
+            for (int d0 = 1; d0 < 6; ++d0) {
+                p0 = __builtin_amdgcn_mfma_f32_32x32x16_bf16(kf[2 * d0], qf[d0], p0, 0, 0, 0);
+                p1 = __builtin_amdgcn_mfma_f32_32x32x16_bf16(kf[2 * d0 + 1], qf[d0], p1, 0, 0, 0);
             }
+            s16x4 vl[8], vh[8];
+#pragma unroll
+            for (int i = 0; i < 8; ++i) { vl[i] = vtr(vb + (i >> 2) * 4096 + (i & 3) * 1024); vh[i] = vtr(vb + (i >> 2) * 4096 + (i & 3) * 1024 + 512); }
+            __builtin_amdgcn_sched_barrier(0);
             if (t == tl) {
                 const int qrel = q0 + wid * 32 + r32 - 64 * t;
 #pragma unroll
                 for (int r = 0; r < 16; ++r) { const int kv = crow(r, hi); if (kv > qrel) p0[r] = -INFINITY; if (kv + 32 > qrel) p1[r] = -INFINITY; }
             }
-            float mx = fmaxf(p0[0], p1[0]);
-#pragma unroll
-            for (int r = 1; r < 16; ++r) mx = fmaxf(mx, fmaxf(p0[r], p1[r]));
-            mx = fmaxf(mx, __shfl_xor(mx, 32));
-            const float m_new = fmaxf(m_run, mx);
-            const float alpha = __builtin_amdgcn_exp2f(m_run - m_new);
+#define MX3(a, b, c) __builtin_fmaxf(__builtin_fmaxf((a), (b)), (c))
+            float ma = MX3(p0[0], p0[1], p1[0]), mb = MX3(p0[2], p0[3], p1[1]); ma = MX3(ma, p1[2], p1[3]);
+#pragma unroll
+            for (int r = 4; r < 16; r += 4) { ma = MX3(ma, p0[r], p0[r + 1]); mb = MX3(mb, p0[r + 2], p0[r + 3]); ma = MX3(ma, p1[r], p1[r + 1]); mb = MX3(mb, p1[r + 2], p1[r + 3]); }
+#undef MX3
+            float rm = fmaxf(ma, mb);
+            { const auto rr = __builtin_amdgcn_permlane32_swap(__float_as_uint(rm), __float_as_uint(rm), false, false); rm = fmaxf(__uint_as_float(rr[0]), __uint_as_float(rr[1])); }
+            if (t == 0 || __any(rm > 8.f)) {
+                const float dl = (t == 0) ? rm : fmaxf(rm, 0.f);
+                mref += dl;
+#pragma unroll
+                for (int r = 0; r < 16; ++r) { p0[r] -= dl; p1[r] -= dl; negm[r] = -mref; }
+                if (t != 0) { const float f = __builtin_amdgcn_exp2f(-dl); l_run *= f;
+#pragma unroll
+                    for (int r = 0; r < 16; ++r) { o0[r] *= f; o1[r] *= f; } }
+            }
             float ls = 0.f;
 #pragma unroll
-            for (int r = 0; r < 16; ++r) { p0[r] = __builtin_amdgcn_exp2f(p0[r] - m_new); p1[r] = __builtin_amdgcn_exp2f(p1[r] - m_new); ls += p0[r] + p1[r]; }
-            l_run = l_run * alpha + ls; m_run = m_new;
-            if (__any(alpha != 1.f)) {
-#pragma unroll
-                for (int r = 0; r < 16; ++r) { o0[r] *= alpha; o1[r] *= alpha; }
-            }
+            for (int r = 0; r < 16; ++r) { p0[r] = __builtin_amdgcn_exp2f(p0[r]); p1[r] = __builtin_amdgcn_exp2f(p1[r]); ls += p0[r] + p1[r]; }
+            l_run += ls;
             bf16x8 pf[4];
             { u32x4 w;
               w.x = cvt2(p0[0], p0[1]); w.y = cvt2(p0[2], p0[3]); w.z = cvt2(p0[4], p0[5]); w.w = cvt2(p0[6], p0[7]); pf[0] = __builtin_bit_cast(bf16x8, w);
               w.x = cvt2(p0[8], p0[9]); w.y = cvt2(p0[10], p0[11]); w.z = cvt2(p0[12], p0[13]); w.w = cvt2(p0[14], p0[15]); pf[1] = __builtin_bit_cast(bf16x8, w);
               w.x = cvt2(p1[0], p1[1]); w.y = cvt2(p1[2], p1[3]); w.z = cvt2(p1[4], p1[5]); w.w = cvt2(p1[6], p1[7]); pf[2] = __builtin_bit_cast(bf16x8, w);
               w.x = cvt2(p1[8], p1[9]); w.y = cvt2(p1[10], p1[11]); w.z = cvt2(p1[12], p1[13]); w.w = cvt2(p1[14], p1[15]); pf[3] = __builtin_bit_cast(bf16x8, w); }
-            const LAS unsigned char* vb = lds + cur * ATT_VSLOT + vfb;
+            __builtin_amdgcn_sched_barrier(0);
 #pragma unroll
             for (int ks = 0; ks < 4; ++ks) {
-                const s16x4 a0 = vtr(vb + ks * 1024), a1 = vtr(vb + ks * 1024 + 512), b0 = vtr(vb + 4096 + ks * 1024), b1 = vtr(vb + 4096 + ks * 1024 + 512);
-                const bf16x8 va = (bf16x8){a0[0], a0[1], a0[2], a0[3], a1[0], a1[1], a1[2], a1[3]}, vbq = (bf16x8){b0[0], b0[1], b0[2], b0[3], b1[0], b1[1], b1[2], b1[3]};
+                const bf16x8 va = (bf16x8){vl[ks][0], vl[ks][1], vl[ks][2], vl[ks][3], vh[ks][0], vh[ks][1], vh[ks][2], vh[ks][3]};
+                const bf16x8 vbq = (bf16x8){vl[4 + ks][0], vl[4 + ks][1], vl[4 + ks][2], vl[4 + ks][3], vh[4 + ks][0], vh[4 + ks][1], vh[4 + ks][2], vh[4 + ks][3]};
                 o0 = __builtin_amdgcn_mfma_f32_32x32x16_bf16(va, pf[ks], o0, 0, 0, 0);
                 o1 = __builtin_amdgcn_mfma_f32_32x32x16_bf16(vbq, pf[ks], o1, 0, 0, 0);
             }
@@ -464,16 +477,17 @@
     }
 #undef ATT_LOAD
 #undef ATT_STORE
-    const float inv = 1.f / (l_run + __shfl_xor(l_run, 32));
+    float lt = l_run; { const auto rr = __builtin_amdgcn_permlane32_swap(__float_as_uint(lt), __float_as_uint(lt), false, false); lt = __uint_as_float(rr[0]) + __uint_as_float(rr[1]); }
+    const float inv = 1.f / lt;
     const bf16_t* zrow = A.SZA + qrow * 512 + h * 64; bf16_t* orow = A.MG + qrow * 1024 + h * 64;
 #pragma unroll
     for (int j = 0; j < 4; ++j) { const int d = 8 * j + 4 * hi;
-        const f32x4 z0 = unpack4(*(const u32x2*)(zrow + d)), z1 = unpack4(*(const u32x2*)(zrow + 32 + d));
+        const f32x4 z0 = unpack4(*(const GAS u32x2*)(zrow + d)), z1 = unpack4(*(const GAS u32x2*)(zrow + 32 + d));
         const f32x4 a = (f32x4){o0[4 * j], o0[4 * j + 1], o0[4 * j + 2], o0[4 * j + 3]} * inv * z0, c = (f32x4){o1[4 * j], o1[4 * j + 1], o1[4 * j + 2], o1[4 * j + 3]} * inv * z1;
-        *(u32x2*)(orow + d) = pack4(a); *(u32x2*)(orow + 32 + d) = pack4(c); }
-}
-
-struct SguT { const bf16_t *GV, *GU, *SZB, *WSP; const float *VSTAT, *g, *bta, *bsp; bf16_t* MG; };
+        *(GAS u32x2*)(orow + d) = pack4(a); *(GAS u32x2*)(orow + 32 + d) = pack4(c); }
+}
+
+struct SguT { const bf16_t *GV, *GU, *SZB, *WSP; const GAS float *VSTAT, *g, *bta, *bsp; bf16_t* MG; };
 __device__ __forceinline__ void sgu_unit(int chunk, int h, const SguT& S, LAS unsigned char* lds) {
     int tid_ = threadIdx.x; asm volatile("" : "+v"(tid_));
     const int tid = tid_, lane = tid & 63, r32 = lane & 31, hi = lane >> 5;
@@ -481,14 +495,14 @@
     const size_t row0 = (size_t)chunk * 128;
     {
         const int s = tid >> 2, ch = tid & 3; const size_t row = row0 + s;
-        const f32x4* st = (const f32x4*)(S.VSTAT + row * 16);
+        const GAS f32x4* st = (const GAS f32x4*)(S.VSTAT + row * 16);
         const f32x4 a = st[0], b = st[1], c = st[2], d = st[3];
         const float s1 = (a[0] + a[2]) + (b[0] + b[2]) + (c[0] + c[2]) + (d[0] + d[2]), s2 = (a[1] + a[3]) + (b[1] + b[3]) + (c[1] + c[3]) + (d[1] + d[3]);
         const float mean = s1 * (1.f / 512.f), var = fmaxf(s2 * (1.f / 512.f) - mean * mean, 0.f), rstd = 1.f / sqrtf(var + EPS);
 #pragma unroll
         for (int dh = 0; dh < 2; ++dh) { const int c0 = h * 64 + dh * 32 + ch * 8;
-            const u32x4 raw = *(const u32x4*)(S.GV + row * 512 + c0);
-            const f32x4 g0 = *(const f32x4*)(S.g + c0), g1 = *(const f32x4*)(S.g + c0 + 4), b0 = *(const f32x4*)(S.bta + c0), b1 = *(const f32x4*)(S.bta + c0 + 4);
+            const u32x4 raw = *(const GAS u32x4*)(S.GV + row * 512 + c0);
+            const f32x4 g0 = *(const GAS f32x4*)(S.g + c0), g1 = *(const GAS f32x4*)(S.g + c0 + 4), b0 = *(const GAS f32x4*)(S.bta + c0), b1 = *(const GAS f32x4*)(S.bta + c0 + 4);
             f32x4 v0 = (f32x4){bf_lo(raw.x), bf_hi(raw.x), bf_lo(raw.y), bf_hi(raw.y)}, v1 = (f32x4){bf_lo(raw.z), bf_hi(raw.z), bf_lo(raw.w), bf_hi(raw.w)};
             v0 = (v0 - mean) * rstd * g0 + b0; v1 = (v1 - mean) * rstd * g1 + b1;
             *(LAS u32x4*)(lds + dh * 8192 + s * 64 + ch * 16) = pack8(v0, v1); }
@@ -503,16 +517,16 @@
     for (int ks = 0; ks < nks; ++ks) {
         const s16x4 a0 = vtr(vb + ks * 1024), a1 = vtr(vb + ks * 1024 + 256);
         const bf16x8 va = (bf16x8){a0[0], a0[1], a0[2], a0[3], a1[0], a1[1], a1[2], a1[3]};
-        const bf16x8 wf = *(const bf16x8*)(wrow + 16 * ks);
+        const bf16x8 wf = *(const GAS bf16x8*)(wrow + 16 * ks);
         acc = __builtin_amdgcn_mfma_f32_32x32x16_bf16(va, wf, acc, 0, 0, 0);
     }
     const float bias = S.bsp[h * 128 + t];
     const size_t row = row0 + t; const int cbase = h * 64 + 32 * db;
 #pragma unroll
     for (int j = 0; j < 4; ++j) { const int c = cbase + 8 * j + 4 * hi;
-        const f32x4 gu = unpack4(*(const u32x2*)(S.GU + row * 512 + c)), zb = unpack4(*(const u32x2*)(S.SZB + row * 512 + c));
+        const f32x4 gu = unpack4(*(const GAS u32x2*)(S.GU + row * 512 + c)), zb = unpack4(*(const GAS u32x2*)(S.SZB + row * 512 + c));
         const f32x4 sv = (f32x4){acc[4 * j], acc[4 * j + 1], acc[4 * j + 2], acc[4 * j + 3]} + bias;
-        *(u32x2*)(S.MG + row * 1024 + 512 + c) = pack4(sv * gu * zb); }
+        *(GAS u32x2*)(S.MG + row * 1024 + 512 + c) = pack4(sv * gu * zb); }
     __syncthreads();
 }
 
@@ -618,22 +632,22 @@
         constexpr int I_IN = (DM / 64) * (N_IN / 32), I_UQ = (256 / 64) * (768 / 32), I_UKV = (128 / 64) * (1024 / 32), I_OUT = (DM / 64) * (DM / 32);
         for (int it = gw; it < I_IN + I_UQ + I_UKV + I_OUT; it += NGW) {
             int r = it;
-            if (r < I_IN) { transpose_item(w_in, DM, D_IN, N_IN, WIN, 0, nullptr, scr, r, lane); continue; } r -= I_IN;
-            if (r < I_UQ) { transpose_item(w_uq, 256, 768, 768, WUQ, 1, q_g, scr, r, lane); continue; } r -= I_UQ;
-            if (r < I_UKV) { transpose_item(w_ukv, 128, 1024, 1024, WUKV, 2, kv_g, scr, r, lane); continue; } r -= I_UKV;
-            transpose_item(w_out, DM, DM, DM, WOUT, 3, nullptr, scr, r, lane);
+            if (r < I_IN) { transpose_item((const GAS float*)w_in, DM, D_IN, N_IN, WIN, 0, nullptr, scr, r, lane); continue; } r -= I_IN;
+            if (r < I_UQ) { transpose_item((const GAS float*)w_uq, 256, 768, 768, WUQ, 1, (const GAS float*)q_g, scr, r, lane); continue; } r -= I_UQ;
+            if (r < I_UKV) { transpose_item((const GAS float*)w_ukv, 128, 1024, 1024, WUKV, 2, (const GAS float*)kv_g, scr, r, lane); continue; } r -= I_UKV;
+            transpose_item((const GAS float*)w_out, DM, DM, DM, WOUT, 3, nullptr, scr, r, lane);
         }
         const int gt = vcu * NTHREADS + tid, NGT = G * NTHREADS;
         for (int i = gt; i < NH * 128 * 128 / 8; i += NGT) {
             const int e = i * 8, tt = (e >> 7) & 127, s0 = e & 127;
-            const f32x4 a = *(const f32x4*)(w_sp + e), b = *(const f32x4*)(w_sp + e + 4); f32x4 a2, b2;
+            const f32x4 a = *(const GAS f32x4*)(w_sp + e), b = *(const GAS f32x4*)(w_sp + e + 4); f32x4 a2, b2;
 #pragma unroll
             for (int j = 0; j < 4; ++j) { a2[j] = (s0 + j <= tt) ? a[j] : 0.f; b2[j] = (s0 + 4 + j <= tt) ? b[j] : 0.f; }
-            *(u32x4*)(WSP + e) = pack8(a2, b2);
+            *(GAS u32x4*)(WSP + e) = pack8(a2, b2);
         }
         for (int i = gt; i < T * DM / 8; i += NGT) {
-            const f32x4 a = *(const f32x4*)(x + (size_t)i * 8), b = *(const f32x4*)(x + (size_t)i * 8 + 4);
-            *(u32x4*)(XB + (size_t)i * 8) = pack8(a, b);
+            const f32x4 a = *(const GAS f32x4*)(x + (size_t)i * 8), b = *(const GAS f32x4*)(x + (size_t)i * 8 + 4);
+            *(GAS u32x4*)(XB + (size_t)i * 8) = pack8(a, b);
         }
     }
     SEAM(0);
@@ -641,7 +655,7 @@
         WSPTR(WIN, bf16_t, WS_WIN); bf16_t *XB = WIN + (WS_XB - WS_WIN) / 2, *CQ = WIN + (WS_CQ - WS_WIN) / 2, *CKV = WIN + (WS_CKV - WS_WIN) / 2, *KR = WIN + (WS_KR - WS_WIN) / 2, *SZA = WIN + (WS_SZA - WS_WIN) / 2;
         float *SSQQ = (float*)(WIN + (WS_SSQQ - WS_WIN) / 2), *SSQKV = (float*)(WIN + (WS_SSQKV - WS_WIN) / 2), *VSTAT = (float*)(WIN + (WS_VSTAT - WS_WIN) / 2);
         pg8::Gemm g{XB, WIN, T, N_IN, DM}; pg8::StaticOrder S; S.init(T, N_IN, G, bx);
-        EpiInProj E{CQ, CKV, KR, SZA, SSQQ, SSQKV, VSTAT, pos};
+        EpiInProj E{CQ, CKV, KR, SZA, (GAS float*)SSQQ, (GAS float*)SSQKV, (GAS float*)VSTAT, (const GAS int*)pos};
         pg8::gemm_phase<EpiInProj, pg8::StaticOrder, true, true>(lds, g, S, E);
     }
     SEAM(1);
@@ -649,10 +663,10 @@
         WSPTR(WIN, bf16_t, WS_WIN); bf16_t *WUQ = WIN + (WS_WUQ - WS_WIN) / 2, *WUKV = WIN + (WS_WUKV - WS_WIN) / 2, *CQ = WIN + (WS_CQ - WS_WIN) / 2, *CKV = WIN + (WS_CKV - WS_WIN) / 2, *QN = WIN + (WS_QN - WS_WIN) / 2, *QR = WIN + (WS_QR - WS_WIN) / 2, *KN = WIN + (WS_KN - WS_WIN) / 2;
         float *SSQQ = (float*)(WIN + (WS_SSQQ - WS_WIN) / 2), *SSQKV = (float*)(WIN + (WS_SSQKV - WS_WIN) / 2);
         { pg8::Gemm g{CQ, WUQ, T, 768, 256}; pg8::StaticOrder S; S.init(T, 768, G, bx);
-          EpiQUp E{QN, QR, SSQQ, pos};
+          EpiQUp E{QN, QR, (const GAS float*)SSQQ, (const GAS int*)pos};
           pg8::gemm_phase<EpiQUp, pg8::StaticOrder, true, true>(lds, g, S, E); }
         { pg8::Gemm g{CKV, WUKV, T, 1024, 128}; pg8::StaticOrder S; S.init(T, 1024, G, bx);
-          EpiKVUp E{KN, SSQKV};
+          EpiKVUp E{KN, (const GAS float*)SSQKV};
           pg8::gemm_phase<EpiKVUp, pg8::StaticOrder, true, true>(lds, g, S, E); }
     }
     SEAM(2);
@@ -667,7 +681,7 @@
             const int qb = (i == 0) ? s : (i == 1) ? 15 - s : (i == 2) ? 16 + s : 31 - s;
             attn_unit(bh >> 3, bh & 7, qb, A, lds);
         }
-        const SguT Sg{GV, GU, SZB, WSP, VSTAT, sgu_g, sgu_b, b_sp, MG};
+        const SguT Sg{GV, GU, SZB, WSP, (const GAS float*)VSTAT, (const GAS float*)sgu_g, (const GAS float*)sgu_b, (const GAS float*)b_sp, MG};
         REP(6) for (int idx = vcu; idx < (T / 128) * NH; idx += G) sgu_unit(idx >> 3, idx & 7, Sg, lds);
     }
     SEAM(3);
@@ -684,9 +698,9 @@
         const int gw = vcu * NWAVES + wave, NGW = G * NWAVES;
         f32x4 gg[4], bb[4];
 #pragma unroll
-        for (int j = 0; j < 4; ++j) { gg[j] = *(const f32x4*)(ln_g + 4 * lane + 256 * j); bb[j] = *(const f32x4*)(ln_b + 4 * lane + 256 * j); }
+        for (int j = 0; j < 4; ++j) { gg[j] = *(const GAS f32x4*)(ln_g + 4 * lane + 256 * j); bb[j] = *(const GAS f32x4*)(ln_b + 4 * lane + 256 * j); }
         for (int m = gw; m < T; m += NGW) {
-            f32x4* rowp = (f32x4*)(args.out + (size_t)m * DM) + lane;
+            GAS f32x4* rowp = (GAS f32x4*)(args.out + (size_t)m * DM) + lane;
             f32x4 v[4]; float s = 0.f;
 #pragma unroll
             for (int j = 0; j < 4; ++j) { v[j] = rowp[64 * j]; s += sum4(v[j]); }
```

Measured after the change: 947.8 us. 8.7% less time.
